# Performance work log

Measured on AMD Instinct MI355X. Metric: run time of the kernel, lower is better.

Reference implementation:

```python
"""Hybrid bidirectional encoder trunk (DEPTH layers) applied to two request groups with shared weights.
Each layer: RMSNorm + adaLN shift/scale from the conditioning vector -> one combined input projection whose
columns are partitioned among three parallel token mixers
  A: differential attention (two softmax maps per head, difference weights the values, learned lambda),
  B: 2-D neighbourhood attention over the (ROWS x GRID_W) token grid with a learned relative-position bias,
  C: dilated sliding-window attention, three head groups with (window, dilation) pairs, outputs mixed by
     their softmax denominators,
each branch multiplied by its own SiLU gate path, projected to D_MODEL, merged by per-channel sigmoid gates,
one output projection, adaLN-gated residual.
Inputs : x_prompt (BATCH, SEQ, D_MODEL), x_sample (DEC_BATCH, DEC_SEQ, D_MODEL),
         c_prompt (BATCH, D_MODEL), c_sample (DEC_BATCH, D_MODEL), per-layer weights stacked on a DEPTH axis.
Outputs: (y_prompt (BATCH, SEQ, D_MODEL), y_sample (DEC_BATCH, DEC_SEQ, D_MODEL)).
"""
import math
import jax, jax.numpy as jnp
from jax import lax

D_MODEL = 1024
BATCH = 4
SEQ = 4096
DEPTH = 2
DEC_BATCH = 32
DEC_SEQ = 2048

GRID_W = 64
N_BRANCH = 3
BRANCH_WIDTH = D_MODEL // 2
ROPE_THETA = 10000.0
EPS = 1e-6
NEG = -1e30
A_QK_DIM = 64
A_V_DIM = 2 * A_QK_DIM
A_HEADS = BRANCH_WIDTH // A_V_DIM
A_QK_WIDTH = 2 * A_HEADS * A_QK_DIM
Q_BLOCK = 128
B_HEAD_DIM = 64
B_HEADS = BRANCH_WIDTH // B_HEAD_DIM
NA_KH = 8
NA_KW = 16
C_GROUPS = ((128, 1), (512, 4), (2048, 16))
C_HEAD_DIM = 128
C_HEADS_PER_GROUP = BRANCH_WIDTH // C_HEAD_DIM
C_HEADS = len(C_GROUPS) * C_HEADS_PER_GROUP
C_QKV_WIDTH = C_HEADS * C_HEAD_DIM
C_QBLOCK = 64
COL_A_Q = 0
COL_A_K = COL_A_Q + A_QK_WIDTH
COL_A_V = COL_A_K + A_QK_WIDTH
COL_B_Q = COL_A_V + BRANCH_WIDTH
COL_B_K = COL_B_Q + BRANCH_WIDTH
COL_B_V = COL_B_K + BRANCH_WIDTH
COL_C_Q = COL_B_V + BRANCH_WIDTH
COL_C_K = COL_C_Q + C_QKV_WIDTH
COL_C_V = COL_C_K + C_QKV_WIDTH
COL_Z = COL_C_V + C_QKV_WIDTH
COL_G = COL_Z + N_BRANCH * BRANCH_WIDTH
IN_WIDTH = COL_G + N_BRANCH * D_MODEL


def rms_norm(x, g):
    xf = x.astype(jnp.float32)
    y = xf * lax.rsqrt(jnp.mean(xf * xf, axis=-1, keepdims=True) + EPS) * g.astype(jnp.float32)
    return y.astype(x.dtype)


def rope_tables(S, d):
    inv = ROPE_THETA ** (-jnp.arange(0, d, 2, dtype=jnp.float32) / d)
    ang = jnp.arange(S, dtype=jnp.float32)[:, None] * inv[None, :]
    return jnp.cos(ang), jnp.sin(ang)


def apply_rope(x, cos, sin):
    half = x.shape[-1] // 2
    xf = x.astype(jnp.float32)
    x1, x2 = xf[..., :half], xf[..., half:]
    return jnp.concatenate([x1 * cos - x2 * sin, x2 * cos + x1 * sin], axis=-1).astype(x.dtype)


def split_heads(t, n, d):
    B, S, _ = t.shape
    return t.reshape(B, S, n, d).transpose(0, 2, 1, 3)


def merge_heads(t):
    B, H, S, d = t.shape
    return t.transpose(0, 2, 1, 3).reshape(B, S, H * d)


def diff_attention(q, k, v, lam):
    B, H, _, S, dq = q.shape
    nblk = S // Q_BLOCK
    scale = dq ** -0.5
    q_blocks = q.reshape(B, H, 2, nblk, Q_BLOCK, dq).transpose(3, 0, 1, 2, 4, 5)

    def block(qb):
        s = jnp.einsum('bhmqd,bhmkd->bhmqk', qb, k).astype(jnp.float32) * scale
        p = jax.nn.softmax(s, axis=-1)
        w = p[:, :, 0] - lam * p[:, :, 1]
        return jnp.einsum('bhqk,bhkd->bhqd', w.astype(v.dtype), v)

    o = lax.map(block, q_blocks)
    return o.transpose(1, 2, 0, 3, 4).reshape(B, H, S, v.shape[-1])


def neighborhood_attention(q, k, v, rpb):
    B, H, S, d = q.shape
    rows = S // GRID_W
    kh = min(NA_KH, rows)
    scale = d ** -0.5
    q = q.reshape(B, H, rows, GRID_W, d)
    k = k.reshape(B, H, rows, GRID_W, d)
    v = v.reshape(B, H, rows, GRID_W, d)
    qc = jnp.arange(GRID_W)
    kc = jnp.arange(GRID_W)
    cs = jnp.clip(qc - NA_KW // 2, 0, GRID_W - NA_KW)
    col_ok = (kc[None, :] >= cs[:, None]) & (kc[None, :] < cs[:, None] + NA_KW)
    col_off = jnp.clip(kc[None, :] - qc[:, None], -(NA_KW - 1), NA_KW - 1) + NA_KW - 1
    rpb_cols = rpb.astype(jnp.float32)[:, :, col_off]

    def row(r):
        rs = jnp.clip(r - kh // 2, 0, rows - kh)
        qr = lax.dynamic_index_in_dim(q, r, axis=2, keepdims=False)
        kr = lax.dynamic_slice_in_dim(k, rs, kh, axis=2)
        vr = lax.dynamic_slice_in_dim(v, rs, kh, axis=2)
        row_off = rs + jnp.arange(kh) - r + NA_KH - 1
        bias = rpb_cols[:, row_off].transpose(0, 2, 1, 3)
        s = jnp.einsum('bhqd,bhrkd->bhqrk', qr, kr).astype(jnp.float32) * scale + bias[None]
        s = jnp.where(col_ok[:, None, :], s, NEG)
        p = jax.nn.softmax(s, axis=(-2, -1))
        return jnp.einsum('bhqrk,bhrkd->bhqd', p.astype(v.dtype), vr)

    o = lax.map(row, jnp.arange(rows))
    return o.transpose(1, 2, 0, 3, 4).reshape(B, H, S, d)


def dilated_group(q, k, v, window, dil):
    B, H, S, d = q.shape
    L = S // dil
    hw = window // (2 * dil)
    scale = d ** -0.5

    def sub(t):
        return t.reshape(B, H, L, dil, d).transpose(0, 1, 3, 2, 4)

    qs, ks, vs = sub(q), sub(k), sub(v)
    nb = -(-L // C_QBLOCK)
    Lp = nb * C_QBLOCK
    span = C_QBLOCK + 2 * hw
    qs = jnp.pad(qs, ((0, 0), (0, 0), (0, 0), (0, Lp - L), (0, 0)))
    kv_pad = ((0, 0), (0, 0), (0, 0), (hw, Lp - L + hw), (0, 0))
    ks = jnp.pad(ks, kv_pad)
    vs = jnp.pad(vs, kv_pad)
    qi = jnp.arange(C_QBLOCK)
    kj = jnp.arange(span)
    band = jnp.abs(kj[None, :] - hw - qi[:, None]) <= hw

    def blk(b):
        start = b * C_QBLOCK
        q_b = lax.dynamic_slice_in_dim(qs, start, C_QBLOCK, axis=3)
        k_b = lax.dynamic_slice_in_dim(ks, start, span, axis=3)
        v_b = lax.dynamic_slice_in_dim(vs, start, span, axis=3)
        key_idx = start + kj - hw
        ok = band & ((key_idx >= 0) & (key_idx < L))[None, :]
        s = jnp.einsum('bhrqd,bhrkd->bhrqk', q_b, k_b).astype(jnp.float32) * scale
        s = jnp.where(ok, s, NEG)
        m = jnp.max(s, axis=-1, keepdims=True)
        e = jnp.exp(s - m)
        den = jnp.sum(e, axis=-1, keepdims=True)
        o = jnp.einsum('bhrqk,bhrkd->bhrqd', (e / den).astype(v_b.dtype), v_b)
        return o, (m + jnp.log(den))[..., 0]

    o, lse = lax.map(blk, jnp.arange(nb))
    o = o.transpose(1, 2, 3, 0, 4, 5).reshape(B, H, dil, Lp, d)[:, :, :, :L]
    lse = lse.transpose(1, 2, 3, 0, 4).reshape(B, H, dil, Lp)[:, :, :, :L]
    o = o.transpose(0, 1, 3, 2, 4).reshape(B, H, S, d)
    lse = lse.transpose(0, 1, 3, 2).reshape(B, H, S)
    return o, lse


def dilated_mixture(q, k, v):
    outs, lses = [], []
    for g, (window, dil) in enumerate(C_GROUPS):
        sl = slice(g * C_HEADS_PER_GROUP, (g + 1) * C_HEADS_PER_GROUP)
        o, lse = dilated_group(q[:, sl], k[:, sl], v[:, sl], window, dil)
        outs.append(o)
        lses.append(lse)
    alpha = jax.nn.softmax(jnp.stack(lses, axis=0), axis=0)
    y = jnp.einsum('gbhs,gbhsd->bhsd', alpha, jnp.stack(outs, axis=0).astype(jnp.float32))
    return y.astype(q.dtype)


def encoder_layer(x, c, layer_idx, cos_a, sin_a, cos_c, sin_c, ln_g, w_ada, b_ada, w_in,
                  qn_a, kn_a, lam_q1, lam_k1, lam_q2, lam_k2, subln_a, qn_b, kn_b, rpb_b,
                  qn_c, kn_c, w_br, w_out):
    B, S, _ = x.shape
    mod = jax.nn.silu(c) @ w_ada + b_ada
    shift, scale, gate = jnp.split(mod, 3, axis=-1)
    h = rms_norm(x, ln_g) * (1.0 + scale[:, None, :]) + shift[:, None, :]

    def cols(lo, width):
        return h @ w_in[:, lo:lo + width]

    qa = cols(COL_A_Q, A_QK_WIDTH).reshape(B, S, A_HEADS, 2, A_QK_DIM).transpose(0, 2, 3, 1, 4)
    ka = cols(COL_A_K, A_QK_WIDTH).reshape(B, S, A_HEADS, 2, A_QK_DIM).transpose(0, 2, 3, 1, 4)
    va = split_heads(cols(COL_A_V, BRANCH_WIDTH), A_HEADS, A_V_DIM)
    qa = apply_rope(rms_norm(qa, qn_a), cos_a, sin_a)
    ka = apply_rope(rms_norm(ka, kn_a), cos_a, sin_a)
    lam_init = 0.8 - 0.6 * math.exp(-0.3 * layer_idx)
    f32 = jnp.float32
    lam = (jnp.exp(jnp.sum(lam_q1.astype(f32) * lam_k1.astype(f32)))
           - jnp.exp(jnp.sum(lam_q2.astype(f32) * lam_k2.astype(f32))) + lam_init)
    ya = diff_attention(qa, ka, va, lam)
    ya = merge_heads(rms_norm(ya, subln_a) * (1.0 - lam_init))

    qb = rms_norm(split_heads(cols(COL_B_Q, BRANCH_WIDTH), B_HEADS, B_HEAD_DIM), qn_b)
    kb = rms_norm(split_heads(cols(COL_B_K, BRANCH_WIDTH), B_HEADS, B_HEAD_DIM), kn_b)
    vb = split_heads(cols(COL_B_V, BRANCH_WIDTH), B_HEADS, B_HEAD_DIM)
    yb = merge_heads(neighborhood_attention(qb, kb, vb, rpb_b))

    qc = apply_rope(rms_norm(split_heads(cols(COL_C_Q, C_QKV_WIDTH), C_HEADS, C_HEAD_DIM), qn_c), cos_c, sin_c)
    kc = apply_rope(rms_norm(split_heads(cols(COL_C_K, C_QKV_WIDTH), C_HEADS, C_HEAD_DIM), kn_c), cos_c, sin_c)
    vc = split_heads(cols(COL_C_V, C_QKV_WIDTH), C_HEADS, C_HEAD_DIM)
    yc = merge_heads(dilated_mixture(qc, kc, vc))

    merged = None
    for i, y_i in enumerate((ya, yb, yc)):
        z = cols(COL_Z + i * BRANCH_WIDTH, BRANCH_WIDTH)
        g = cols(COL_G + i * D_MODEL, D_MODEL)
        u = jax.nn.sigmoid(g) * ((y_i * jax.nn.silu(z)) @ w_br[i])
        merged = u if merged is None else merged + u
    out = merged @ w_out
    return x + gate[:, None, :] * out


def setup_inputs(seed: int = 0) -> dict:
    key = jax.random.key(seed)
    ks = jax.random.split(key, 22)
    f32 = jnp.float32

    def nrm(k, shape, s):
        return jax.random.normal(k, shape, f32) * s

    def gain(k, shape):
        return 1.0 + 0.02 * jax.random.normal(k, shape, f32)

    return {
        'x_prompt': nrm(ks[0], (BATCH, SEQ, D_MODEL), 1.0),
        'x_sample': nrm(ks[1], (DEC_BATCH, DEC_SEQ, D_MODEL), 1.0),
        'c_prompt': nrm(ks[2], (BATCH, D_MODEL), 1.0),
        'c_sample': nrm(ks[3], (DEC_BATCH, D_MODEL), 1.0),
        'ln_g': gain(ks[4], (DEPTH, D_MODEL)),
        'w_ada': nrm(ks[5], (DEPTH, D_MODEL, 3 * D_MODEL), D_MODEL ** -0.5),
        'b_ada': nrm(ks[6], (DEPTH, 3 * D_MODEL), 0.02),
        'w_in': nrm(ks[7], (DEPTH, D_MODEL, IN_WIDTH), D_MODEL ** -0.5),
        'qn_a': gain(ks[8], (DEPTH, A_QK_DIM)),
        'kn_a': gain(ks[9], (DEPTH, A_QK_DIM)),
        'lam_q1': nrm(ks[10], (DEPTH, A_QK_DIM), 0.1),
        'lam_k1': nrm(ks[11], (DEPTH, A_QK_DIM), 0.1),
        'lam_q2': nrm(ks[12], (DEPTH, A_QK_DIM), 0.1),
        'lam_k2': nrm(ks[13], (DEPTH, A_QK_DIM), 0.1),
        'subln_a': gain(ks[14], (DEPTH, A_V_DIM)),
        'qn_b': gain(ks[15], (DEPTH, B_HEAD_DIM)),
        'kn_b': gain(ks[16], (DEPTH, B_HEAD_DIM)),
        'rpb_b': nrm(ks[17], (DEPTH, B_HEADS, 2 * NA_KH - 1, 2 * NA_KW - 1), 0.1),
        'qn_c': gain(ks[18], (DEPTH, C_HEAD_DIM)),
        'kn_c': gain(ks[19], (DEPTH, C_HEAD_DIM)),
        'w_br': nrm(ks[20], (DEPTH, N_BRANCH, BRANCH_WIDTH, D_MODEL), BRANCH_WIDTH ** -0.5),
        'w_out': nrm(ks[21], (DEPTH, D_MODEL, D_MODEL), D_MODEL ** -0.5),
    }


def reference(x_prompt, x_sample, c_prompt, c_sample, ln_g, w_ada, b_ada, w_in, qn_a, kn_a,
              lam_q1, lam_k1, lam_q2, lam_k2, subln_a, qn_b, kn_b, rpb_b, qn_c, kn_c, w_br, w_out):
    def run(x, c):
        S = x.shape[1]
        cos_a, sin_a = rope_tables(S, A_QK_DIM)
        cos_c, sin_c = rope_tables(S, C_HEAD_DIM)
        for l in range(DEPTH):
            x = encoder_layer(x, c, l, cos_a, sin_a, cos_c, sin_c, ln_g[l], w_ada[l], b_ada[l], w_in[l],
                              qn_a[l], kn_a[l], lam_q1[l], lam_k1[l], lam_q2[l], lam_k2[l], subln_a[l],
                              qn_b[l], kn_b[l], rpb_b[l], qn_c[l], kn_c[l], w_br[l], w_out[l])
        return x

    y_prompt = run(x_prompt, c_prompt)
    y_sample = run(x_sample, c_sample)
    return (y_prompt, y_sample)
```

## Files before the change

### kernel.hip

```cpp
#include <hip/hip_runtime.h>
#include <hip/hip_cooperative_groups.h>
#include <cstdio>
#include <cstdint>
namespace cg = cooperative_groups;
__device__ __forceinline__ int otid() { int t = threadIdx.x; asm volatile("" : "+v"(t)); return t; }
namespace pg8 {
#define PG8_LAS __attribute__((address_space(3)))
typedef unsigned short bf16_t;
typedef short bf16x8 __attribute__((ext_vector_type(8)));
typedef float f32x4 __attribute__((ext_vector_type(4)));
typedef unsigned u32x4 __attribute__((ext_vector_type(4)));
constexpr int BM = 256, BK = 64, HALF = 128, HTB = HALF * BK * 2  , STAGE_BYTES = 8 * HTB, NXCD = 8, WGM = 8;

__host__ __device__ __forceinline__ int lds_byte(int r, int c) { const int st = (r >> 4) * 2 + (c >> 5), rr = r & 15, cc = c & 31, ob = rr * 64 + cc * 2; return st * 1024 + (ob ^ (((ob >> 9) & 1) << 5)); }
__host__ __device__ __forceinline__ void stage_rc(int b, int& R, int& C) { const int st = b / 1024, sb = b % 1024, swz = sb ^ (((sb >> 9) & 1) << 5); R = (st >> 1) * 16 + swz / 64; C = (st & 1) * 32 + (swz % 64) / 2; }
__host__ __device__ __forceinline__ int perm32(int rho) { const int n = rho >> 4, i = rho & 15; return 8 * (i >> 2) + 4 * n + (i & 3); }

struct Unit { int pm, pn; };
struct Gemm { const bf16_t* A; const bf16_t* Bt; int M, N, K; };

struct StaticOrder {
    int nM, nN, nwg, G, c;
    __host__ __device__ void init(int M, int N, int G_, int c_) { nM = M / BM; nN = N / BM; nwg = nM * nN; G = G_; c = c_; }
    __host__ __device__ bool next(int i, Unit& u) const {
        const long L = (long)i * G + c; if (L >= nwg) return false;
        int wgid = (int)L; { const int q = nwg / NXCD, r = nwg % NXCD, xcd = wgid % NXCD, off = wgid / NXCD; wgid = (xcd < r ? xcd * (q + 1) : r * (q + 1) + (xcd - r) * q) + off; }
        const int nig = WGM * nN, gid = wgid / nig, fm = gid * WGM, gsz = (nM - fm) < WGM ? (nM - fm) : WGM;
        u.pm = fm + ((wgid % nig) % gsz); u.pn = (wgid % nig) / gsz; return true;
    }
    __device__ __forceinline__ void a_ready(const Unit&) const {}
    __device__ __forceinline__ void done(const Unit&) const {}
};

__device__ __forceinline__ unsigned cvt_pk_bf16(float lo, float hi) { unsigned r; asm volatile("v_cvt_pk_bf16_f32 %0, %1, %2" : "=v"(r) : "v"(lo), "v"(hi)); return r; }

template <class Epi, class Sched, bool ALIGN_EPI = false, bool SP2 = false>
__device__ __forceinline__ void gemm_phase(PG8_LAS unsigned char* lds, const Gemm g, const Sched& S, const Epi& E) {
    const int tid = otid(), wid = __builtin_amdgcn_readfirstlane(tid >> 6), lane = tid & 63, wr = wid >> 2, wc = wid & 3, fr = lane & 15, fq = lane >> 4;
    const int K = g.K, nt = K / BK;
    unsigned voffA[2], voffB[2];
#pragma unroll
    for (int i = 0; i < 2; ++i) { int R, C; stage_rc(tid * 16 + i * 8192, R, C); const int Rb = Epi::PERM ? ((R & ~31) + perm32(R & 31)) : R;
        voffA[i] = (unsigned)(R * K + C) * 2u; voffB[i] = (unsigned)(Rb * K + C) * 2u; }
    const size_t kstep = (size_t)(BK * 2);
    const size_t hstep = (size_t)HALF * K * 2;
    const size_t tstep = 2 * hstep;
    const unsigned ldsw = (unsigned)wid * 1024u;
    const int aoff = lds_byte(wr * 64 + fr, fq * 8), boff = lds_byte(wc * 32 + fr, fq * 8);
#define PG8_SA(b, h) (((b) * 2 + (h)) * HTB)
#define PG8_SB(b, h) ((4 + (b) * 2 + (h)) * HTB)
#define PG8_STAGE(bufoff, gbase, voff) do { _Pragma("unroll") for (int _i = 0; _i < 2; ++_i) \
        __builtin_amdgcn_global_load_lds((const unsigned*)((const char*)(gbase) + (voff)[_i]), (PG8_LAS unsigned*)(lds + (bufoff) + ldsw + _i * 8192), 16, 0, 0); } while (0)
#define PG8_LDA(dst, b, h) do { _Pragma("unroll") for (int m = 0; m < 4; ++m) _Pragma("unroll") for (int k = 0; k < 2; ++k) dst[m][k] = *(const PG8_LAS bf16x8*)(lds + PG8_SA(b, h) + aoff + m * 2048 + k * 1024); } while (0)
#define PG8_LDB(dst, b, h) do { _Pragma("unroll") for (int n = 0; n < 2; ++n) _Pragma("unroll") for (int k = 0; k < 2; ++k) dst[n][k] = *(const PG8_LAS bf16x8*)(lds + PG8_SB(b, h) + boff + n * 2048 + k * 1024); } while (0)
#define PG8_MMA(ai, bj, At, Bt) do { __builtin_amdgcn_s_setprio(1); _Pragma("unroll") for (int m = 0; m < 4; ++m) _Pragma("unroll") for (int n = 0; n < 2; ++n) _Pragma("unroll") for (int k = 0; k < 2; ++k) \
        acc[ai][bj][m][n] = __builtin_amdgcn_mfma_f32_16x16x32_bf16(Bt[n][k], At[m][k], acc[ai][bj][m][n], 0, 0, 0); __builtin_amdgcn_s_setprio(0); } while (0)
#define PG8_WAIT_V(n) asm volatile("s_waitcnt vmcnt(" #n ")" ::: "memory")
#define PG8_WAIT_L(n) asm volatile("s_waitcnt lgkmcnt(" #n ")" ::: "memory")
#define PG8_BAR __builtin_amdgcn_s_barrier()
#define PG8_SCHED __builtin_amdgcn_sched_barrier(0)
    Unit cur, nxt; int ui = 0;
    if (!S.next(0, cur)) return;
    f32x4 acc[2][2][4][2];
#pragma unroll
    for (int a = 0; a < 2; ++a)
#pragma unroll
        for (int b = 0; b < 2; ++b)
#pragma unroll
            for (int m = 0; m < 4; ++m)
#pragma unroll
                for (int n = 0; n < 2; ++n) acc[a][b][m][n] = (f32x4){0.f, 0.f, 0.f, 0.f};
    bf16x8 At[4][2], B0[2][2], B1[2][2];
    const char* cA = (const char*)g.A + (size_t)cur.pm * tstep; const char* cB = (const char*)g.Bt + (size_t)cur.pn * tstep;
    S.a_ready(cur);
    if constexpr (SP2) {
        PG8_STAGE(PG8_SB(0, 0), cB, voffB); PG8_STAGE(PG8_SB(0, 1), cB + hstep, voffB); PG8_STAGE(PG8_SA(0, 0), cA, voffA); PG8_STAGE(PG8_SA(0, 1), cA + hstep, voffA);
        if (wr == 1) PG8_BAR;
        PG8_WAIT_V(2); PG8_BAR;
        PG8_STAGE(PG8_SB(1, 0), cB + kstep, voffB); PG8_STAGE(PG8_SA(1, 0), cA + kstep, voffA); PG8_STAGE(PG8_SB(1, 1), cB + hstep + kstep, voffB);
        PG8_WAIT_V(6); PG8_BAR;
    } else {
        PG8_STAGE(PG8_SB(0, 0), cB, voffB); PG8_STAGE(PG8_SA(0, 0), cA, voffA); PG8_STAGE(PG8_SB(0, 1), cB + hstep, voffB); PG8_STAGE(PG8_SA(0, 1), cA + hstep, voffA);
        if (wr == 1) PG8_BAR;
        PG8_WAIT_V(4); PG8_BAR;
        PG8_STAGE(PG8_SB(1, 0), cB + kstep, voffB); PG8_STAGE(PG8_SA(1, 0), cA + kstep, voffA); PG8_STAGE(PG8_SB(1, 1), cB + hstep + kstep, voffB);
        PG8_WAIT_V(6); PG8_BAR;
    }
    for (;;) {
        const bool has_next = S.next(ui + 1, nxt);
        const char* nA = has_next ? (const char*)g.A + (size_t)nxt.pm * tstep : cA; const char* nB = has_next ? (const char*)g.Bt + (size_t)nxt.pn * tstep : cB;
        for (int t = 0; t < nt; t += 2) {
            const bool last = (t == nt - 2);
            const char* a1 = cA + (size_t)(t + 1) * kstep;
            const char* a2 = last ? nA : cA + (size_t)(t + 2) * kstep; const char* b2 = last ? nB : cB + (size_t)(t + 2) * kstep;
            const char* a3 = a2 + kstep; const char* b3 = b2 + kstep;
            if (last && has_next) S.a_ready(nxt);
            if constexpr (SP2) {
            PG8_LDB(B0, 0, 0); PG8_LDB(B1, 0, 1); PG8_SCHED; PG8_LDA(At, 0, 0); PG8_STAGE(PG8_SA(1, 1), a1 + hstep, voffA);
            PG8_WAIT_V(8); PG8_WAIT_L(0); PG8_BAR; PG8_MMA(0, 0, At, B0); PG8_MMA(0, 1, At, B1); PG8_BAR; PG8_SCHED;
            PG8_LDA(At, 0, 1); PG8_STAGE(PG8_SB(0, 0), b2, voffB); PG8_STAGE(PG8_SB(0, 1), b2 + hstep, voffB); PG8_STAGE(PG8_SA(0, 0), a2, voffA);
            PG8_WAIT_V(8); PG8_WAIT_L(0); PG8_BAR; PG8_MMA(1, 0, At, B0); PG8_MMA(1, 1, At, B1); PG8_BAR; PG8_SCHED;
            PG8_LDB(B0, 1, 0); PG8_LDB(B1, 1, 1); PG8_SCHED; PG8_LDA(At, 1, 0); PG8_STAGE(PG8_SA(0, 1), a2 + hstep, voffA);
            PG8_WAIT_V(8); PG8_WAIT_L(0); PG8_BAR; PG8_MMA(0, 0, At, B0); PG8_MMA(0, 1, At, B1); PG8_BAR; PG8_SCHED;
            PG8_LDA(At, 1, 1); PG8_STAGE(PG8_SB(1, 0), b3, voffB); PG8_STAGE(PG8_SB(1, 1), b3 + hstep, voffB); PG8_STAGE(PG8_SA(1, 0), a3, voffA);
            PG8_WAIT_V(8); PG8_WAIT_L(0); PG8_BAR; PG8_MMA(1, 0, At, B0); PG8_MMA(1, 1, At, B1); PG8_BAR; PG8_SCHED;
            } else {
            PG8_LDB(B0, 0, 0); PG8_SCHED; PG8_LDA(At, 0, 0); PG8_STAGE(PG8_SA(1, 1), a1 + hstep, voffA);
            PG8_WAIT_L(8); PG8_BAR; PG8_WAIT_L(0); PG8_MMA(0, 0, At, B0); PG8_BAR; PG8_SCHED;
            PG8_LDB(B1, 0, 1); PG8_STAGE(PG8_SB(0, 0), b2, voffB);
            PG8_BAR; PG8_WAIT_L(0); PG8_MMA(0, 1, At, B1); PG8_BAR;
            PG8_LDA(At, 0, 1); PG8_STAGE(PG8_SA(0, 0), a2, voffA);
            PG8_BAR; PG8_WAIT_L(0); PG8_MMA(1, 0, At, B0); PG8_BAR; PG8_SCHED;
            PG8_STAGE(PG8_SB(0, 1), b2 + hstep, voffB);
            PG8_WAIT_V(6); PG8_BAR; PG8_MMA(1, 1, At, B1); PG8_BAR;
            PG8_LDB(B0, 1, 0); PG8_SCHED; PG8_LDA(At, 1, 0); PG8_STAGE(PG8_SA(0, 1), a2 + hstep, voffA);
            PG8_WAIT_L(8); PG8_BAR; PG8_WAIT_L(0); PG8_MMA(0, 0, At, B0); PG8_BAR; PG8_SCHED;
            PG8_LDB(B1, 1, 1); PG8_STAGE(PG8_SB(1, 0), b3, voffB);
            PG8_BAR; PG8_WAIT_L(0); PG8_MMA(0, 1, At, B1); PG8_BAR;
            PG8_LDA(At, 1, 1); PG8_STAGE(PG8_SA(1, 0), a3, voffA);
            PG8_BAR; PG8_WAIT_L(0); PG8_MMA(1, 0, At, B0); PG8_BAR; PG8_SCHED;
            PG8_STAGE(PG8_SB(1, 1), b3 + hstep, voffB);
            PG8_WAIT_V(6); PG8_BAR; PG8_MMA(1, 1, At, B1); PG8_BAR;
            }
        }
        if constexpr (ALIGN_EPI) { if (wr == 0) PG8_BAR; }
        if constexpr (!Epi::AFTER_DRAIN) { E(acc, cur, wr, wc, fr, fq); S.done(cur); }
        if (!has_next) break;
#pragma unroll
        for (int a = 0; a < 2; ++a)
#pragma unroll
            for (int b = 0; b < 2; ++b)
#pragma unroll
                for (int m = 0; m < 4; ++m)
#pragma unroll
                    for (int n = 0; n < 2; ++n) acc[a][b][m][n] = (f32x4){0.f, 0.f, 0.f, 0.f};
        cur = nxt; cA = nA; cB = nB; ++ui;
        if constexpr (ALIGN_EPI) { if (wr == 1) PG8_BAR; }
    }
    PG8_WAIT_V(0);
    if constexpr (!ALIGN_EPI) { if (wr == 0) PG8_BAR; }
    PG8_BAR;
    if constexpr (Epi::AFTER_DRAIN) { E.fused(acc, cur, wr, wc, fr, fq, lds, wid, lane); S.done(cur); }
#undef PG8_SA
#undef PG8_SB
#undef PG8_STAGE
#undef PG8_LDA
#undef PG8_LDB
#undef PG8_MMA
#undef PG8_WAIT_V
#undef PG8_WAIT_L
#undef PG8_BAR
#undef PG8_SCHED
}
}

#define LAS __attribute__((address_space(3)))
#ifndef PH_MASK
#define PH_MASK 0xFFF
#endif
#ifndef DUP_PH
#define DUP_PH -1
#endif
typedef unsigned short bf16_t;
typedef short bf16x8 __attribute__((ext_vector_type(8)));
typedef short s16x4 __attribute__((ext_vector_type(4)));
typedef short v4i16_t __attribute__((ext_vector_type(4)));
typedef float f32x2 __attribute__((ext_vector_type(2)));
typedef float f32x4 __attribute__((ext_vector_type(4)));
typedef float f32x16 __attribute__((ext_vector_type(16)));
typedef unsigned u32x2 __attribute__((ext_vector_type(2)));
typedef unsigned u32x4 __attribute__((ext_vector_type(4)));
typedef __bf16 bf16x2_t __attribute__((ext_vector_type(2)));

constexpr int DM = 1024, NIN = 12288, TC = 16384, NCHUNK = 5, NSEQ = 36, NTHR = 512;
constexpr int COL_A_Q = 0, COL_A_K = 512, COL_A_V = 1024, COL_B_Q = 1536, COL_B_K = 2048, COL_B_V = 2560, COL_C_Q = 3072, COL_C_K = 4608,
              COL_C_V = 6144, COL_Z = 7680, COL_G = 9216;
constexpr float EPS = 1e-6f, LOG2E = 1.4426950408889634f, NEGBIG = -1e30f;

constexpr size_t WS_WIN = 0;
constexpr size_t WS_WBR = WS_WIN + 2ull * NIN * DM * 2;
constexpr size_t WS_WOUT = WS_WBR + 2ull * 3072 * 512 * 2;
constexpr size_t WS_MOD = WS_WOUT + 2ull * DM * DM * 2;
constexpr size_t WS_COSA = WS_MOD + 2ull * NSEQ * 3072 * 4;
constexpr size_t WS_SINA = WS_COSA + 4096ull * 32 * 4;
constexpr size_t WS_COSC = WS_SINA + 4096ull * 32 * 4;
constexpr size_t WS_SINC = WS_COSC + 4096ull * 64 * 4;
constexpr size_t WS_LAM = WS_SINC + 4096ull * 64 * 4;
constexpr size_t WS_GAIN = WS_LAM + 256;
constexpr size_t WS_BAR = WS_GAIN + 2 * 6 * 128 * 4;
constexpr size_t WS_H = WS_BAR + 16384;
constexpr size_t WS_P = WS_H + (size_t)TC * DM * 2;
constexpr size_t WS_T = WS_P + (size_t)TC * NIN * 2;
constexpr size_t WS_OC = WS_T + 3ull * TC * 512 * 2;
constexpr size_t WS_LSE = WS_OC + (size_t)TC * 1536 * 2;
constexpr size_t WS_MT = WS_LSE + (size_t)TC * 12 * 4;
constexpr size_t WS_MB = WS_MT + (size_t)TC * DM * 4;
constexpr size_t WS_END = WS_MB + (size_t)TC * DM * 2;

constexpr int LDS_BYTES = 159744;
constexpr int XCH_OFF = 131072;
constexpr int NPHASE = 1 + NCHUNK * 2 * 6;

struct Params { const float* in[22]; float* out; unsigned char* ws; int ph_lo, ph_hi; };

__device__ __forceinline__ unsigned pk2(float lo, float hi) { f32x2 v = {lo, hi}; bf16x2_t b = __builtin_convertvector(v, bf16x2_t); return __builtin_bit_cast(unsigned, b); }
__device__ __forceinline__ float bflo(unsigned u) { return __uint_as_float(u << 16); }
__device__ __forceinline__ float bfhi(unsigned u) { return __uint_as_float(u & 0xffff0000u); }
__device__ __forceinline__ float wave_sum(float v) {
#pragma unroll
    for (int o = 32; o >= 1; o >>= 1) v += __shfl_xor(v, o);
    return v;
}
__device__ __forceinline__ float fast_exp2(float x) { return __builtin_amdgcn_exp2f(x); }
__device__ __forceinline__ float sigmoidf_(float x) { return __builtin_amdgcn_rcpf(1.f + __builtin_amdgcn_exp2f(x * -1.4426950408889634f)); }
__device__ __forceinline__ float siluf_(float x) { return x * sigmoidf_(x); }

__host__ __device__ __forceinline__ int tile_type(int pn) {
    if (pn < 4) return 1; if (pn < 6) return 0; if (pn < 10) return 2; if (pn < 12) return 0; if (pn < 24) return 3; if (pn < 30) return 0; if (pn < 36) return 4; return 5;
}
__device__ __forceinline__ int phys_row(int col) {
    const int pn = col >> 8, lc = col & 255, ty = tile_type(pn);
    if (ty == 1 || ty == 2) { const int wc = (lc >> 6) & 3, bj = (lc >> 5) & 1, rest = lc & 31; return (pn << 8) + 128 * bj + 32 * wc + rest; }
    if (ty == 3) { const int hh = lc >> 7, bj = (lc >> 6) & 1, w0 = (lc >> 5) & 1, rest = lc & 31; return (pn << 8) + 128 * bj + 32 * (2 * hh + w0) + rest; }
    return col;
}

__device__ __forceinline__ void transpose_item(const float* __restrict__ W, int K, int N, bf16_t* Bt, int kt, int nt, bool perm, LAS float* tile) {
    const int t = otid(), k0 = kt * 64, n0 = nt * 64;
#pragma unroll
    for (int i = 0; i < 8; ++i) { const int k = i * 8 + (t >> 6), n = t & 63; tile[k * 65 + n] = W[(size_t)(k0 + k) * N + n0 + n]; }
    __syncthreads();
    const int n = t >> 3, kk = (t & 7) * 8;
    u32x4 w;
    w.x = pk2(tile[(kk + 0) * 65 + n], tile[(kk + 1) * 65 + n]); w.y = pk2(tile[(kk + 2) * 65 + n], tile[(kk + 3) * 65 + n]);
    w.z = pk2(tile[(kk + 4) * 65 + n], tile[(kk + 5) * 65 + n]); w.w = pk2(tile[(kk + 6) * 65 + n], tile[(kk + 7) * 65 + n]);
    const int col = n0 + n, row = perm ? phys_row(col) : col;
    *(u32x4*)(Bt + (size_t)row * K + k0 + kk) = w;
    __syncthreads();
}

__device__ __forceinline__ void mod_item(const Params& p, int item, LAS float* sc) {
    const int l = item / 48, cb = item % 48, t = otid();
    const float* cp = p.in[2]; const float* cs = p.in[3];
    for (int i = t; i < NSEQ * 1024; i += NTHR) { const int s = i >> 10, k = i & 1023; const float c = (s < 4) ? cp[s * 1024 + k] : cs[(s - 4) * 1024 + k]; sc[i] = siluf_(c); }
    __syncthreads();
    const int col = t & 63, ks = t >> 6;
    const float* w = p.in[5] + (size_t)l * 1024 * 3072 + cb * 64 + col;
    float acc[NSEQ];
#pragma unroll
    for (int s = 0; s < NSEQ; ++s) acc[s] = 0.f;
    for (int k = ks * 128; k < ks * 128 + 128; ++k) {
        const float wv = w[(size_t)k * 3072];
#pragma unroll
        for (int s = 0; s < NSEQ; ++s) acc[s] += sc[s * 1024 + k] * wv;
    }
    __syncthreads();
#pragma unroll
    for (int s = 0; s < NSEQ; ++s) sc[(ks * NSEQ + s) * 64 + col] = acc[s];
    __syncthreads();
    float* mod = (float*)(p.ws + WS_MOD) + (size_t)l * NSEQ * 3072;
    const float* b = p.in[6] + (size_t)l * 3072;
    for (int i = t; i < NSEQ * 64; i += NTHR) {
        const int s = i >> 6, c = i & 63; float v = 0.f;
#pragma unroll
        for (int q = 0; q < 8; ++q) v += sc[(q * NSEQ + s) * 64 + c];
        mod[s * 3072 + cb * 64 + c] = v + b[cb * 64 + c];
    }
    __syncthreads();
}

__device__ __forceinline__ void phase_pre(const Params& p, LAS unsigned char* lds) {
    LAS float* scr = (LAS float*)lds;
    const int G = gridDim.x, bid = blockIdx.x, t = otid();
    constexpr int N_MOD = 96, N_WIN = 16 * 192, N_WBR = 3 * 8 * 16, N_WOUT = 16 * 16, PER_L = N_WIN + N_WBR + N_WOUT;
    for (int item = bid; item < N_MOD + 2 * PER_L; item += G) {
        if (item < N_MOD) { mod_item(p, item, scr); continue; }
        int it = item - N_MOD; const int l = it / PER_L; it -= l * PER_L;
        if (it < N_WIN) { transpose_item(p.in[7] + (size_t)l * DM * NIN, DM, NIN, (bf16_t*)(p.ws + WS_WIN) + (size_t)l * NIN * DM, it & 15, it >> 4, true, scr); }
        else if (it < N_WIN + N_WBR) { it -= N_WIN; const int br = it >> 7, r = it & 127;
            transpose_item(p.in[20] + ((size_t)l * 3 + br) * 512 * 1024, 512, 1024, (bf16_t*)(p.ws + WS_WBR) + ((size_t)l * 3 + br) * 1024 * 512, r & 7, r >> 3, false, scr); }
        else { it -= N_WIN + N_WBR; transpose_item(p.in[21] + (size_t)l * DM * DM, DM, DM, (bf16_t*)(p.ws + WS_WOUT) + (size_t)l * DM * DM, it & 15, it >> 4, false, scr); }
    }
    const int gt = bid * NTHR + t, gn = G * NTHR;
    float* cosA = (float*)(p.ws + WS_COSA); float* sinA = (float*)(p.ws + WS_SINA); float* cosC = (float*)(p.ws + WS_COSC); float* sinC = (float*)(p.ws + WS_SINC);
    for (int i = gt; i < 4096 * 96; i += gn) {
        int pos, j; float inv; float* cd; float* sd;
        if (i < 4096 * 32) { pos = i >> 5; j = i & 31; inv = exp2f(-(float)j * (13.287712379549449f / 32.f)); cd = cosA + i; sd = sinA + i; }
        else { const int i2 = i - 4096 * 32; pos = i2 >> 6; j = i2 & 63; inv = exp2f(-(float)j * (13.287712379549449f / 64.f)); cd = cosC + i2; sd = sinC + i2; }
        double x = (double)pos * (double)inv * 0.15915494309189535;
        x -= floor(x);
        const float r = (float)(x * 6.283185307179586);
        *cd = __cosf(r); *sd = __sinf(r);
    }
    if (bid == 1) {
        float* gt = (float*)(p.ws + WS_GAIN);
        for (int i = t; i < 2 * 6 * 128; i += NTHR) {
            const int l = i / 768, w = (i % 768) >> 7, d = i & 127; float v = 0.f;
            if (w == 0) { if (d < 64) v = p.in[8][l * 64 + d]; } else if (w == 1) { if (d < 64) v = p.in[9][l * 64 + d]; }
            else if (w == 2) { if (d < 64) v = p.in[15][l * 64 + d]; } else if (w == 3) { if (d < 64) v = p.in[16][l * 64 + d]; }
            else if (w == 4) v = p.in[18][l * 128 + d]; else v = p.in[19][l * 128 + d];
            gt[i] = v;
        }
    }
    if (bid == 0 && t < 2) {
        const int l = t; float a = 0.f, b = 0.f;
        for (int i = 0; i < 64; ++i) { a += p.in[10][l * 64 + i] * p.in[11][l * 64 + i]; b += p.in[12][l * 64 + i] * p.in[13][l * 64 + i]; }
        const float lam_init = 0.8f - 0.6f * expf(-0.3f * (float)l);
        float* L = (float*)(p.ws + WS_LAM);
        L[l] = expf(a) - expf(b) + lam_init; L[2 + l] = 1.f - lam_init;
    }
}

__device__ __forceinline__ void phase_h(const float* __restrict__ xin, const float* __restrict__ lng, const float* __restrict__ mod_l, int seq0, int slog, bf16_t* H) {
    const int wave = otid() >> 6, lane = otid() & 63;
    for (int row = blockIdx.x * 8 + wave; row < TC; row += gridDim.x * 8) {
        const float* xr = xin + (size_t)row * DM;
        f32x4 v[4]; float ss = 0.f;
#pragma unroll
        for (int j = 0; j < 4; ++j) { v[j] = *(const f32x4*)(xr + j * 256 + lane * 4); ss += v[j][0] * v[j][0] + v[j][1] * v[j][1] + v[j][2] * v[j][2] + v[j][3] * v[j][3]; }
        ss = wave_sum(ss);
        const float rstd = rsqrtf(ss * (1.f / 1024.f) + EPS);
        const float* md = mod_l + (size_t)(seq0 + (row >> slog)) * 3072;
#pragma unroll
        for (int j = 0; j < 4; ++j) {
            const int col = j * 256 + lane * 4;
            const f32x4 g = *(const f32x4*)(lng + col), sh = *(const f32x4*)(md + col), sc = *(const f32x4*)(md + 1024 + col);
            const f32x4 h = v[j] * rstd * g * (sc + 1.0f) + sh;
            u32x2 o; o.x = pk2(h[0], h[1]); o.y = pk2(h[2], h[3]);
            *(u32x2*)(H + (size_t)row * DM + col) = o;
        }
    }
}

__device__ __forceinline__ u32x4 pack8(const f32x4& a, const f32x4& b) { u32x4 w; w.x = pk2(a[0], a[1]); w.y = pk2(a[2], a[3]); w.z = pk2(b[0], b[1]); w.w = pk2(b[2], b[3]); return w; }
__device__ __forceinline__ float dot4(const f32x4& a) { return a[0] * a[0] + a[1] * a[1] + a[2] * a[2] + a[3] * a[3]; }

struct EpiIn {
    static constexpr bool PERM = true, AFTER_DRAIN = false;
    bf16_t* P; const float* cosA; const float* sinA; const float* cosC; const float* sinC;
    const float* gtab; int smask; LAS float* xch;
    __device__ __forceinline__ static void piece(f32x4 a, f32x4 b, float rs, const float* glo, const float* ghi, const float* cp, const float* sp, bool rope, u32x2& pa, u32x2& pb) {
        a = a * rs * *(const f32x4*)glo; b = b * rs * *(const f32x4*)ghi;
        if (rope) { const f32x4 c = *(const f32x4*)cp, sn = *(const f32x4*)sp; const f32x4 na = a * c - b * sn, nb = b * c + a * sn; a = na; b = nb; }
        pa.x = pk2(a[0], a[1]); pa.y = pk2(a[2], a[3]); pb.x = pk2(b[0], b[1]); pb.y = pk2(b[2], b[3]);
    }
    __device__ __forceinline__ void operator()(const f32x4 (&acc)[2][2][4][2], const pg8::Unit& u, int wr, int wc, int fr, int fq) const {
        const int pn = u.pn, ty = tile_type(pn);
        const int rl0 = wr * 64 + fr;
        const size_t rowg0 = (size_t)u.pm * 256 + rl0;
        if (ty == 1 || ty == 2) {
            const bool isq = (ty == 1) ? (pn < 2) : (pn < 8);
            const float* g = gtab + ((ty == 1 ? 0 : 2) + (isq ? 0 : 1)) * 128 + 8 * fq;
            const float qs = isq ? 0.125f * LOG2E : 1.f;
            bf16_t* pb = P + rowg0 * NIN + pn * 256 + 64 * wc + 8 * fq;
#pragma unroll
            for (int ai = 0; ai < 2; ++ai)
#pragma unroll
                for (int m = 0; m < 4; ++m) {
                    float ss = dot4(acc[ai][0][m][0]) + dot4(acc[ai][0][m][1]) + dot4(acc[ai][1][m][0]) + dot4(acc[ai][1][m][1]);
                    ss += __shfl_xor(ss, 16); ss += __shfl_xor(ss, 32);
                    const float rs = rsqrtf(ss * (1.f / 64.f) + EPS) * qs;
                    const int roff = ai * 128 + m * 16;
                    const int pos = (int)((rowg0 + roff) & (size_t)smask);
                    const float* cp = cosA + pos * 32 + 8 * fq; const float* sp = sinA + pos * 32 + 8 * fq;
                    u32x2 pa0, pb0, pa1, pb1;
                    piece(acc[ai][0][m][0], acc[ai][1][m][0], rs, g, g + 32, cp, sp, ty == 1, pa0, pb0);
                    piece(acc[ai][0][m][1], acc[ai][1][m][1], rs, g + 4, g + 36, cp + 4, sp + 4, ty == 1, pa1, pb1);
                    *(u32x4*)(pb + (size_t)roff * NIN) = (u32x4){pa0.x, pa0.y, pa1.x, pa1.y};
                    *(u32x4*)(pb + (size_t)roff * NIN + 32) = (u32x4){pb0.x, pb0.y, pb1.x, pb1.y};
                    __builtin_amdgcn_sched_barrier(0);
                }
        } else if (ty == 3) {
            const bool isq = pn < 18;
            const float qs = isq ? 0.08838834764831845f * LOG2E : 1.f;
            const int hh = wc >> 1, w0 = wc & 1;
#pragma unroll
            for (int ai = 0; ai < 2; ++ai)
#pragma unroll
                for (int m = 0; m < 4; ++m) {
                    float ss = dot4(acc[ai][0][m][0]) + dot4(acc[ai][0][m][1]) + dot4(acc[ai][1][m][0]) + dot4(acc[ai][1][m][1]);
                    ss += __shfl_xor(ss, 16); ss += __shfl_xor(ss, 32);
                    if (fq == 0) xch[(ai * 128 + m * 16 + rl0) * 4 + wc] = ss;
                    __builtin_amdgcn_sched_barrier(0);
                }
            __syncthreads();
            const int dlo = 32 * w0 + 8 * fq;
            const float* g = gtab + (isq ? 4 : 5) * 128 + dlo;
            bf16_t* pb = P + rowg0 * NIN + pn * 256 + 128 * hh + dlo;
#pragma unroll
            for (int ai = 0; ai < 2; ++ai)
#pragma unroll
                for (int m = 0; m < 4; ++m) {
                    const int roff = ai * 128 + m * 16;
                    const f32x2 t2 = *(LAS const f32x2*)(xch + (roff + rl0) * 4 + 2 * hh);
                    const float rs = rsqrtf((t2[0] + t2[1]) * (1.f / 128.f) + EPS) * qs;
                    const int pos = (int)((rowg0 + roff) & (size_t)smask);
                    const float* cp = cosC + pos * 64 + dlo; const float* sp = sinC + pos * 64 + dlo;
                    u32x2 pa0, pb0, pa1, pb1;
                    piece(acc[ai][0][m][0], acc[ai][1][m][0], rs, g, g + 64, cp, sp, true, pa0, pb0);
                    piece(acc[ai][0][m][1], acc[ai][1][m][1], rs, g + 4, g + 68, cp + 4, sp + 4, true, pa1, pb1);
                    *(u32x4*)(pb + (size_t)roff * NIN) = (u32x4){pa0.x, pa0.y, pa1.x, pa1.y};
                    *(u32x4*)(pb + (size_t)roff * NIN + 64) = (u32x4){pb0.x, pb0.y, pb1.x, pb1.y};
                    __builtin_amdgcn_sched_barrier(0);
                }
        } else {
            bf16_t* pb = P + rowg0 * NIN + pn * 256 + 32 * wc + 8 * fq;
#pragma unroll
            for (int ai = 0; ai < 2; ++ai)
#pragma unroll
                for (int m = 0; m < 4; ++m)
#pragma unroll
                    for (int bj = 0; bj < 2; ++bj) {
                        f32x4 v0 = acc[ai][bj][m][0], v1 = acc[ai][bj][m][1];
                        if (ty == 4) {
#pragma unroll
                            for (int e = 0; e < 4; ++e) { v0[e] = siluf_(v0[e]); v1[e] = siluf_(v1[e]); }
                        } else if (ty == 5) {
#pragma unroll
                            for (int e = 0; e < 4; ++e) { v0[e] = sigmoidf_(v0[e]); v1[e] = sigmoidf_(v1[e]); }
                        }
                        *(u32x4*)(pb + (size_t)(ai * 128 + m * 16) * NIN + bj * 128) = pack8(v0, v1);
                        __builtin_amdgcn_sched_barrier(0);
                    }
        }
    }
};

struct BrOrder {
    int G, c;
    __device__ __forceinline__ bool next(int i, pg8::Unit& u) const {
        const int tk = i / 3, br = i - 3 * tk, tile = c + tk * G; if (tile >= 256) return false;
        u.pm = (tile >> 2) + br * 64; u.pn = (tile & 3) + br * 4; return true;
    }
    __device__ __forceinline__ void a_ready(const pg8::Unit&) const {}
    __device__ __forceinline__ void done(const pg8::Unit&) const {}
};

struct EpiBr {
    static constexpr bool PERM = true, AFTER_DRAIN = false;
    const bf16_t* P; float* MT; bf16_t* MB;
    __device__ __forceinline__ void operator()(const f32x4 (&acc)[2][2][4][2], const pg8::Unit& u, int wr, int wc, int fr, int fq) const {
        const int br = u.pm >> 6, pm = u.pm & 63, pn = u.pn & 3;
        const size_t row0 = (size_t)pm * 256 + wr * 64 + fr; const int col0 = pn * 256 + 32 * wc + 8 * fq;
#pragma unroll
        for (int ai = 0; ai < 2; ++ai)
#pragma unroll
            for (int m = 0; m < 4; ++m)
#pragma unroll
                for (int bj = 0; bj < 2; ++bj) {
                    const size_t row = row0 + ai * 128 + m * 16; const int col = col0 + bj * 128;
                    const u32x4 sg = *(const u32x4*)(P + row * NIN + COL_G + br * 1024 + col);
                    f32x4 v0 = acc[ai][bj][m][0], v1 = acc[ai][bj][m][1];
                    v0[0] *= bflo(sg.x); v0[1] *= bfhi(sg.x); v0[2] *= bflo(sg.y); v0[3] *= bfhi(sg.y);
                    v1[0] *= bflo(sg.z); v1[1] *= bfhi(sg.z); v1[2] *= bflo(sg.w); v1[3] *= bfhi(sg.w);
                    float* mt = MT + row * DM + col;
                    if (br > 0) { v0 += *(const f32x4*)mt; v1 += *(const f32x4*)(mt + 4); }
                    if (br < 2) { *(f32x4*)mt = v0; *(f32x4*)(mt + 4) = v1; }
                    else *(u32x4*)(MB + row * DM + col) = pack8(v0, v1);
                }
    }
};

struct EpiOut {
    static constexpr bool PERM = true, AFTER_DRAIN = false;
    const float* xin; float* xout; const float* mod_l; int seq0, slog;
    __device__ __forceinline__ void operator()(const f32x4 (&acc)[2][2][4][2], const pg8::Unit& u, int wr, int wc, int fr, int fq) const {
        const size_t row0 = (size_t)u.pm * 256 + wr * 64 + fr; const int col0 = u.pn * 256 + 32 * wc + 8 * fq;
#pragma unroll
        for (int ai = 0; ai < 2; ++ai)
#pragma unroll
            for (int m = 0; m < 4; ++m) {
                const size_t row = row0 + ai * 128 + m * 16;
                const float* gt = mod_l + (size_t)(seq0 + (int)(row >> slog)) * 3072 + 2048;
#pragma unroll
                for (int bj = 0; bj < 2; ++bj) {
                    const int col = col0 + bj * 128;
                    const f32x4 g0 = *(const f32x4*)(gt + col), g1 = *(const f32x4*)(gt + col + 4);
                    const f32x4 x0 = *(const f32x4*)(xin + row * DM + col), x1 = *(const f32x4*)(xin + row * DM + col + 4);
                    *(f32x4*)(xout + row * DM + col) = x0 + g0 * acc[ai][bj][m][0];
                    *(f32x4*)(xout + row * DM + col + 4) = x1 + g1 * acc[ai][bj][m][1];
                }
            }
    }
};

struct AttnCtx { const bf16_t* P; bf16_t* T; bf16_t* OC; float* LSE; const float* subln; const float* rpb; float lam, oml; int S, slog; };

__device__ __forceinline__ int crow(int i, int h) { return (i & 3) + 8 * (i >> 2) + 4 * h; }
__device__ __forceinline__ s16x4 vtr(LAS const unsigned char* p) { return __builtin_bit_cast(s16x4, __builtin_amdgcn_ds_read_tr16_b64_v4i16((LAS v4i16_t*)p)); }
#define MFMA32(a, b, c) __builtin_amdgcn_mfma_f32_32x32x16_bf16((a), (b), (c), 0, 0, 0)

template <int DQK, int DV, int MODE>
__device__ __forceinline__ void attn_item(LAS unsigned char* lds, int item, const AttnCtx& cx) {
    constexpr int KP = DQK * 2 + 16, VP = DV * 2 + 64, KBY = 64 * KP, VBY = 64 * VP, HB = KBY + VBY;
    constexpr int NQF = DQK / 16, NDV = DV / 32, NKP = DQK / 32, NVP = DV / 32, KPR = DQK / 8, VPR = DV / 8;
    static_assert(4 * HB + 4096 <= LDS_BYTES, "attention LDS");
    const int tid = otid(), lane = tid & 63, wave = __builtin_amdgcn_readfirstlane(tid >> 6), hf = wave >> 2, wq = wave & 3, r = lane & 31, h = lane >> 5, th = tid & 255;
    const int S = cx.S, slog = cx.slog;
    const bf16_t* __restrict__ P = cx.P;
    int head, tok0, seqbase, qcol, kcol, vcol, ntiles, qtok;
    int na_rows = 0, na_rs0 = 0, na_rq = 0, na_cq = 0, na_rsq = 0, na_csq = 0;
    int c_dlog = 0, c_rho = 0, c_l0 = 0, c_L = 0, c_lq = 0;
    if (MODE == 0) {
        head = item & 3; tok0 = (item >> 2) * 128; seqbase = tok0 & ~(S - 1);
        qcol = COL_A_Q + head * 128 + hf * 64; kcol = COL_A_K + head * 128 + hf * 64; vcol = COL_A_V + head * 128; ntiles = S >> 6;
        qtok = tok0 + 32 * wq + r;
    } else if (MODE == 1) {
        const int unit = item * 2 + hf; head = unit & 7; tok0 = (unit >> 3) * 128; seqbase = tok0 & ~(S - 1);
        qcol = COL_B_Q + head * 64; kcol = COL_B_K + head * 64; vcol = COL_B_V + head * 64; ntiles = 9;
        qtok = tok0 + 32 * wq + r;
        na_rows = S >> 6; const int r0 = (tok0 - seqbase) >> 6; na_rs0 = min(max(r0 - 4, 0), na_rows - 8);
        na_rq = r0 + (wq >> 1); na_cq = 32 * (wq & 1) + r; na_rsq = min(max(na_rq - 4, 0), na_rows - 8); na_csq = min(max(na_cq - 8, 0), 48);
    } else {
        const int unit = item * 2 + hf; head = unit % 12; const int blk = unit / 12; tok0 = blk * 128; seqbase = tok0 & ~(S - 1);
        qcol = COL_C_Q + head * 128; kcol = COL_C_K + head * 128; vcol = COL_C_V + head * 128; ntiles = 4;
        c_dlog = 2 * (head >> 2); const int b = (tok0 - seqbase) >> 7; c_rho = b & ((1 << c_dlog) - 1); c_l0 = (b >> c_dlog) * 128; c_L = S >> c_dlog;
        c_lq = c_l0 + 32 * wq + r; qtok = seqbase + (c_lq << c_dlog) + c_rho;
    }
    auto ktok = [&](int j, int kr) -> int {
        if (MODE == 0) return seqbase + 64 * j + kr;
        if (MODE == 1) return seqbase + min(na_rs0 + j, na_rows - 1) * 64 + kr;
        const int lk = min(max(c_l0 - 64 + 64 * j + kr, 0), c_L - 1); return seqbase + (lk << c_dlog) + c_rho;
    };
    const bool loadV = !(MODE == 0 && hf == 1);
    u32x4 kreg[NKP], vreg[NVP];
    auto gload = [&](int j) {
#pragma unroll
        for (int i = 0; i < NKP; ++i) { const int pid = th + 256 * i, row = pid / KPR, cp = pid % KPR; kreg[i] = *(const u32x4*)(P + (size_t)ktok(j, row) * NIN + kcol + cp * 8); }
        if (loadV) {
#pragma unroll
            for (int i = 0; i < NVP; ++i) { const int pid = th + 256 * i, row = pid / VPR, cp = pid % VPR; vreg[i] = *(const u32x4*)(P + (size_t)ktok(j, row) * NIN + vcol + cp * 8); }
        }
    };
    auto lstore = [&](int b) {
        LAS unsigned char* base = lds + (b * 2 + hf) * HB;
#pragma unroll
        for (int i = 0; i < NKP; ++i) { const int pid = th + 256 * i, row = pid / KPR, cp = pid % KPR; *(LAS u32x4*)(base + row * KP + cp * 16) = kreg[i]; }
        if (loadV) {
#pragma unroll
            for (int i = 0; i < NVP; ++i) { const int pid = th + 256 * i, row = pid / VPR, cp = pid % VPR; *(LAS u32x4*)(base + KBY + row * VP + cp * 16) = vreg[i]; }
        }
    };
    LAS float* biasL = (LAS float*)(lds + 4 * HB) + hf * 512;
    gload(0);
    bf16x8 qf[NQF];
#pragma unroll
    for (int ks = 0; ks < NQF; ++ks) qf[ks] = *(const bf16x8*)(P + (size_t)qtok * NIN + qcol + 16 * ks + 8 * h);
    if (MODE == 1) { for (int i = th; i < 465; i += 256) biasL[i] = cx.rpb[head * 465 + i] * LOG2E; }
    lstore(0);
    f32x16 O[NDV];
#pragma unroll
    for (int d = 0; d < NDV; ++d)
#pragma unroll
        for (int i = 0; i < 16; ++i) O[d][i] = 0.f;
    float mrun = NEGBIG, lrun = 0.f;
    __syncthreads();
    const int q4 = (lane & 15) >> 2, p4 = lane & 3, rblk = (lane >> 4) & 1;
    for (int j = 0; j < ntiles; ++j) {
        if (j + 1 < ntiles) gload(j + 1);
        bool active = true;
        if (MODE == 1) { const int rk = na_rs0 + j; active = (rk >= na_rsq) && (rk < na_rsq + 8); }
        if (MODE == 2) { const int lk0 = c_l0 - 64 + 64 * j; active = ((wq < 2) ? (j <= 2) : (j >= 1)) && (lk0 + 63 >= 0) && (lk0 < c_L); }
        if (active) {
            LAS const unsigned char* Kb = lds + ((j & 1) * 2 + hf) * HB;
            LAS const unsigned char* Vb = lds + ((j & 1) * 2 + (MODE == 0 ? 0 : hf)) * HB + KBY;
            f32x16 s0, s1;
#pragma unroll
            for (int i = 0; i < 16; ++i) { s0[i] = 0.f; s1[i] = 0.f; }
#pragma unroll
            for (int ks = 0; ks < NQF; ++ks) {
                const bf16x8 k0 = *(LAS const bf16x8*)(Kb + r * KP + (16 * ks + 8 * h) * 2);
                const bf16x8 k1 = *(LAS const bf16x8*)(Kb + (32 + r) * KP + (16 * ks + 8 * h) * 2);
                s0 = MFMA32(k0, qf[ks], s0); s1 = MFMA32(k1, qf[ks], s1);
            }
            if (MODE == 1) {
                const int rk = na_rs0 + j; const int bbase = (rk - na_rq + 7) * 31 + 15 - na_cq;
#pragma unroll
                for (int i = 0; i < 16; ++i) {
                    const int ck0 = crow(i, h), ck1 = ck0 + 32;
                    const bool v0 = (ck0 >= na_csq) && (ck0 < na_csq + 16), v1 = (ck1 >= na_csq) && (ck1 < na_csq + 16);
                    const float b0 = biasL[v0 ? bbase + ck0 : 0], b1 = biasL[v1 ? bbase + ck1 : 0];
                    s0[i] = v0 ? s0[i] + b0 : NEGBIG; s1[i] = v1 ? s1[i] + b1 : NEGBIG;
                }
            }
            if (MODE == 2) {
                const int lk0 = c_l0 - 64 + 64 * j;
#pragma unroll
                for (int i = 0; i < 16; ++i) {
                    const int lka = lk0 + crow(i, h), lkb = lka + 32;
                    const bool v0 = (lka >= 0) && (lka < c_L) && (abs(lka - c_lq) <= 64), v1 = (lkb >= 0) && (lkb < c_L) && (abs(lkb - c_lq) <= 64);
                    s0[i] = v0 ? s0[i] : NEGBIG; s1[i] = v1 ? s1[i] : NEGBIG;
                }
            }
            float mx = fmaxf(s0[0], s1[0]);
#pragma unroll
            for (int i = 1; i < 16; ++i) mx = fmaxf(mx, fmaxf(s0[i], s1[i]));
            mx = fmaxf(mx, __shfl_xor(mx, 32));
            const float mn = fmaxf(mrun, mx), alpha = fast_exp2(mrun - mn);
            mrun = mn;
            float ps = 0.f;
#pragma unroll
            for (int i = 0; i < 16; ++i) { s0[i] = fast_exp2(s0[i] - mn); s1[i] = fast_exp2(s1[i] - mn); ps += s0[i] + s1[i]; }
            lrun = lrun * alpha + ps;
#pragma unroll
            for (int d = 0; d < NDV; ++d)
#pragma unroll
                for (int i = 0; i < 16; ++i) O[d][i] *= alpha;
            bf16x8 pa[2][2];
            { u32x4 w;
              w.x = pk2(s0[0], s0[1]); w.y = pk2(s0[2], s0[3]); w.z = pk2(s0[4], s0[5]); w.w = pk2(s0[6], s0[7]); pa[0][0] = __builtin_bit_cast(bf16x8, w);
              w.x = pk2(s0[8], s0[9]); w.y = pk2(s0[10], s0[11]); w.z = pk2(s0[12], s0[13]); w.w = pk2(s0[14], s0[15]); pa[0][1] = __builtin_bit_cast(bf16x8, w);
              w.x = pk2(s1[0], s1[1]); w.y = pk2(s1[2], s1[3]); w.z = pk2(s1[4], s1[5]); w.w = pk2(s1[6], s1[7]); pa[1][0] = __builtin_bit_cast(bf16x8, w);
              w.x = pk2(s1[8], s1[9]); w.y = pk2(s1[10], s1[11]); w.z = pk2(s1[12], s1[13]); w.w = pk2(s1[14], s1[15]); pa[1][1] = __builtin_bit_cast(bf16x8, w); }
            LAS const unsigned char* vl = Vb + (4 * h + q4) * VP + (16 * rblk + 4 * p4) * 2;
#pragma unroll
            for (int d = 0; d < NDV; ++d)
#pragma unroll
                for (int t = 0; t < 2; ++t)
#pragma unroll
                    for (int sp = 0; sp < 2; ++sp) {
                        const s16x4 lo = vtr(vl + (32 * t + 16 * sp) * VP + d * 64);
                        const s16x4 hi = vtr(vl + (32 * t + 16 * sp + 8) * VP + d * 64);
                        const bf16x8 vf = __builtin_shufflevector(lo, hi, 0, 1, 2, 3, 4, 5, 6, 7);
                        O[d] = MFMA32(vf, pa[t][sp], O[d]);
                    }
        }
        if (j + 1 < ntiles) lstore((j + 1) & 1);
        __syncthreads();
    }
    const float lt = lrun + __shfl_xor(lrun, 32);
    const float inv = 1.f / lt;
    if (MODE == 0) {
        LAS float* X = (LAS float*)lds;
        if (hf == 1) {
#pragma unroll
            for (int d = 0; d < NDV; ++d)
#pragma unroll
                for (int g4 = 0; g4 < 4; ++g4) {
                    f32x4 v = {O[d][4 * g4] * inv, O[d][4 * g4 + 1] * inv, O[d][4 * g4 + 2] * inv, O[d][4 * g4 + 3] * inv};
                    *(LAS f32x4*)(X + (32 * wq + r) * 132 + 32 * d + 8 * g4 + 4 * h) = v;
                }
        }
        __syncthreads();
        if (hf == 0) {
            float ss = 0.f;
#pragma unroll
            for (int d = 0; d < NDV; ++d)
#pragma unroll
                for (int g4 = 0; g4 < 4; ++g4) {
                    const f32x4 o2 = *(LAS const f32x4*)(X + (32 * wq + r) * 132 + 32 * d + 8 * g4 + 4 * h);
#pragma unroll
                    for (int e = 0; e < 4; ++e) { const float o = O[d][4 * g4 + e] * inv - cx.lam * o2[e]; O[d][4 * g4 + e] = o; ss += o * o; }
                }
            ss += __shfl_xor(ss, 32);
            const float rstd = rsqrtf(ss * (1.f / 128.f) + EPS) * cx.oml;
#pragma unroll
            for (int d = 0; d < NDV; ++d)
#pragma unroll
                for (int g4 = 0; g4 < 4; ++g4) {
                    const int dv = 32 * d + 8 * g4 + 4 * h;
                    const f32x4 gn = *(const f32x4*)(cx.subln + dv);
                    const u32x2 sz = *(const u32x2*)(P + (size_t)qtok * NIN + COL_Z + head * 128 + dv);
                    u32x2 o;
                    o.x = pk2(O[d][4 * g4] * rstd * gn[0] * bflo(sz.x), O[d][4 * g4 + 1] * rstd * gn[1] * bfhi(sz.x));
                    o.y = pk2(O[d][4 * g4 + 2] * rstd * gn[2] * bflo(sz.y), O[d][4 * g4 + 3] * rstd * gn[3] * bfhi(sz.y));
                    *(u32x2*)(cx.T + (size_t)qtok * 512 + head * 128 + dv) = o;
                }
        }
        __syncthreads();
    } else if (MODE == 1) {
#pragma unroll
        for (int d = 0; d < NDV; ++d)
#pragma unroll
            for (int g4 = 0; g4 < 4; ++g4) {
                const int dv = 32 * d + 8 * g4 + 4 * h;
                const u32x2 sz = *(const u32x2*)(P + (size_t)qtok * NIN + COL_Z + 512 + head * 64 + dv);
                u32x2 o;
                o.x = pk2(O[d][4 * g4] * inv * bflo(sz.x), O[d][4 * g4 + 1] * inv * bfhi(sz.x));
                o.y = pk2(O[d][4 * g4 + 2] * inv * bflo(sz.y), O[d][4 * g4 + 3] * inv * bfhi(sz.y));
                *(u32x2*)(cx.T + (size_t)TC * 512 + (size_t)qtok * 512 + head * 64 + dv) = o;
            }
    } else {
#pragma unroll
        for (int d = 0; d < NDV; ++d)
#pragma unroll
            for (int g4 = 0; g4 < 4; ++g4) {
                const int dv = 32 * d + 8 * g4 + 4 * h;
                u32x2 o; o.x = pk2(O[d][4 * g4] * inv, O[d][4 * g4 + 1] * inv); o.y = pk2(O[d][4 * g4 + 2] * inv, O[d][4 * g4 + 3] * inv);
                *(u32x2*)(cx.OC + (size_t)qtok * 1536 + head * 128 + dv) = o;
            }
        if (h == 0) cx.LSE[(size_t)qtok * 12 + head] = mrun + __log2f(lt);
    }
}

constexpr int N_ITEM_A = (TC / 128) * 4, N_ITEM_B = (TC / 128) * 8 / 2, N_ITEM_C = (TC / 128) * 12 / 2;
__device__ __forceinline__ void phase_attn(LAS unsigned char* lds, const AttnCtx& cx) {
    const int G = gridDim.x, c = blockIdx.x;
    for (int rep = 0; rep < (DUP_PH == 20 ? 2 : 1); ++rep)
    if (PH_MASK & 8) for (int it = c; it < N_ITEM_A; it += G) attn_item<64, 128, 0>(lds, it, cx);
    for (int rep = 0; rep < (DUP_PH == 21 ? 2 : 1); ++rep)
    if (PH_MASK & 16) for (int it = c; it < N_ITEM_C; it += G) attn_item<128, 128, 2>(lds, it, cx);
    for (int rep = 0; rep < (DUP_PH == 22 ? 2 : 1); ++rep)
    if (PH_MASK & 32) for (int it = c; it < N_ITEM_B; it += G) attn_item<64, 64, 1>(lds, it, cx);
}

__device__ __forceinline__ void phase_cmix(const bf16_t* __restrict__ P, const bf16_t* __restrict__ OC, const float* __restrict__ LSE, bf16_t* T2) {
    for (int idx = blockIdx.x * NTHR + otid(); idx < TC * 64; idx += gridDim.x * NTHR) {
        const int tok = idx >> 6, c8 = idx & 63, hh = c8 >> 4, dv = (c8 & 15) * 8;
        const float l0 = LSE[(size_t)tok * 12 + hh], l1 = LSE[(size_t)tok * 12 + 4 + hh], l2 = LSE[(size_t)tok * 12 + 8 + hh];
        const float mx = fmaxf(l0, fmaxf(l1, l2));
        float w0 = fast_exp2(l0 - mx), w1 = fast_exp2(l1 - mx), w2 = fast_exp2(l2 - mx);
        const float iw = 1.f / (w0 + w1 + w2); w0 *= iw; w1 *= iw; w2 *= iw;
        const u32x4 a = *(const u32x4*)(OC + (size_t)tok * 1536 + hh * 128 + dv), b = *(const u32x4*)(OC + (size_t)tok * 1536 + (4 + hh) * 128 + dv),
                    c = *(const u32x4*)(OC + (size_t)tok * 1536 + (8 + hh) * 128 + dv), z = *(const u32x4*)(P + (size_t)tok * NIN + COL_Z + 1024 + hh * 128 + dv);
        u32x4 o;
        o.x = pk2((w0 * bflo(a.x) + w1 * bflo(b.x) + w2 * bflo(c.x)) * bflo(z.x), (w0 * bfhi(a.x) + w1 * bfhi(b.x) + w2 * bfhi(c.x)) * bfhi(z.x));
        o.y = pk2((w0 * bflo(a.y) + w1 * bflo(b.y) + w2 * bflo(c.y)) * bflo(z.y), (w0 * bfhi(a.y) + w1 * bfhi(b.y) + w2 * bfhi(c.y)) * bfhi(z.y));
        o.z = pk2((w0 * bflo(a.z) + w1 * bflo(b.z) + w2 * bflo(c.z)) * bflo(z.z), (w0 * bfhi(a.z) + w1 * bfhi(b.z) + w2 * bfhi(c.z)) * bfhi(z.z));
        o.w = pk2((w0 * bflo(a.w) + w1 * bflo(b.w) + w2 * bflo(c.w)) * bflo(z.w), (w0 * bfhi(a.w) + w1 * bfhi(b.w) + w2 * bfhi(c.w)) * bfhi(z.w));
        *(u32x4*)(T2 + (size_t)tok * 512 + hh * 128 + dv) = o;
    }
}

#define XB_TMO      128
#define XB_XCNT(j)  (256  + 64 * (j))
#define XB_XSUB(j)  (1280 + 64 * (j))
#define XB_XGEN(j)  (2304 + 64 * (j))
#define XB_TOP      3328
#define XB_TOPGEN   3392
#define XCD_BAR_WORDS 3456
#define XB_SPIN_CAP (1u << 18)

__device__ __forceinline__ unsigned xb_ld(unsigned* p)              { return __hip_atomic_load(p, __ATOMIC_RELAXED, __HIP_MEMORY_SCOPE_AGENT); }
__device__ __forceinline__ unsigned xb_add(unsigned* p, unsigned v) { return __hip_atomic_fetch_add(p, v, __ATOMIC_RELAXED, __HIP_MEMORY_SCOPE_AGENT); }
__device__ __forceinline__ unsigned xb_xcc_id() { return (unsigned)__builtin_amdgcn_s_getreg((3 << 11) | 20) & 0xFu; }
#define XB_SPIN(cond, bar) do { unsigned _sp = 0; while (cond) { __builtin_amdgcn_s_sleep(1); \
    if ((++_sp & 255u) == 0u) { if (xb_ld(&(bar)[XB_TMO])) break; if (_sp > XB_SPIN_CAP) { atomicAdd(&(bar)[XB_TMO], 1u); break; } } } } while (0)

struct XcdBarrier {
    unsigned* bar; unsigned x;
    volatile LAS unsigned* st;
};

__device__ __forceinline__ XcdBarrier xcd_barrier_post(unsigned* bar, volatile LAS unsigned* st) {
    XcdBarrier b; b.bar = bar; b.x = xb_xcc_id(); b.st = st;
    if (threadIdx.x == 0) (void)xb_add(&bar[XB_XCNT(b.x)], 1u);
    return b;
}
__device__ __forceinline__ void xcd_barrier_complete(unsigned* bar, unsigned x, unsigned& nloc, unsigned& nx) {
    const unsigned G = gridDim.x * gridDim.y * gridDim.z;
    unsigned sum, cnt, mine, sp = 0u;
    for (;;) {
        sum = 0u; cnt = 0u; mine = 0u;
#pragma unroll
        for (unsigned j = 0; j < 16; ++j) { const unsigned c = xb_ld(&bar[XB_XCNT(j)]); sum += c; cnt += (c > 0u) ? 1u : 0u; mine = (j == x) ? c : mine; }
        if (sum == G) break;
        __builtin_amdgcn_s_sleep(1);
        if ((++sp & 255u) == 0u) { if (xb_ld(&bar[XB_TMO])) break; if (sp > XB_SPIN_CAP) { atomicAdd(&bar[XB_TMO], 1u); break; } }
    }
    nloc = mine > 0u ? mine : 1u; nx = cnt > 0u ? cnt : 1u;
}

__device__ __forceinline__ void xcd_barrier(const XcdBarrier& b) {
    asm volatile("s_waitcnt vmcnt(0)" ::: "memory");
    __syncthreads();
    if (threadIdx.x == 0) {
        unsigned* bar = b.bar;
        __builtin_amdgcn_s_waitcnt(0);
        unsigned nloc = b.st[0], nx = b.st[1];
        if (nloc == 0u) { xcd_barrier_complete(bar, b.x, nloc, nx); b.st[0] = nloc; b.st[1] = nx; }
        const unsigned old = xb_add(&bar[XB_XSUB(b.x)], 1u);
        const unsigned gen = old / nloc;
        if (old + 1u == (gen + 1u) * nloc) {
            __builtin_amdgcn_fence(__ATOMIC_RELEASE, "agent");
            asm volatile("s_waitcnt vmcnt(0)" ::: "memory");
            const unsigned og = xb_add(&bar[XB_TOP], 1u);
            const unsigned tg = og / nx;
            if (og + 1u == (tg + 1u) * nx) xb_add(&bar[XB_TOPGEN], 1u);
            else XB_SPIN(xb_ld(&bar[XB_TOPGEN]) == tg, bar);
            __builtin_amdgcn_fence(__ATOMIC_ACQUIRE, "agent");
            xb_add(&bar[XB_XGEN(b.x)], 1u);
            asm volatile("s_waitcnt vmcnt(0)" ::: "memory");
        } else {
            XB_SPIN(xb_ld(&bar[XB_XGEN(b.x)]) == gen, bar);
            __builtin_amdgcn_fence(__ATOMIC_ACQUIRE, "agent");
            asm volatile("s_waitcnt vmcnt(0)" ::: "memory");
        }
    }
    __syncthreads();
}

#ifndef ONE_LAUNCH
#define ONE_LAUNCH 1
#endif

__global__ void __launch_bounds__(NTHR, 2) mega(Params p) {
    extern __shared__ __attribute__((aligned(16))) unsigned char lds_raw[];
    LAS unsigned char* lds = (LAS unsigned char*)lds_raw;
    unsigned char* ws = p.ws;
    volatile LAS unsigned* bst = (volatile LAS unsigned*)(lds + LDS_BYTES - 16);
    if (threadIdx.x < 2) bst[threadIdx.x] = 0u;
    __syncthreads();
    XcdBarrier bar; bar.bar = (unsigned*)(ws + WS_BAR); bar.x = 0; bar.st = bst;
    if (p.ph_hi - p.ph_lo > 1) bar = xcd_barrier_post((unsigned*)(ws + WS_BAR), bst);
    for (int ph = p.ph_lo; ph < p.ph_hi; ++ph) {
        if (ph > p.ph_lo) { if (ph == 1) cg::this_grid().sync(); else xcd_barrier(bar); }
        if (ph == 0) { for (int rep = 0; rep < (DUP_PH == 30 ? 2 : 1); ++rep) { if (PH_MASK & 1) phase_pre(p, lds); } continue; }
        const int q = ph - 1, cl = q / 6, k = q - cl * 6, c = cl >> 1, l = cl & 1;
        const int S = (c == 0) ? 4096 : 2048, slog = (c == 0) ? 12 : 11, seq0 = (c == 0) ? 0 : 4 + (c - 1) * 8;
        const float* xin = (l == 0) ? ((c == 0) ? p.in[0] : p.in[1] + (size_t)(c - 1) * TC * DM) : p.out + (size_t)c * TC * DM;
        float* xout = p.out + (size_t)c * TC * DM;
        const float* mod_l = (const float*)(ws + WS_MOD) + (size_t)l * NSEQ * 3072;
        bf16_t* H = (bf16_t*)(ws + WS_H); bf16_t* P = (bf16_t*)(ws + WS_P); bf16_t* T = (bf16_t*)(ws + WS_T); bf16_t* OC = (bf16_t*)(ws + WS_OC);
        float* LSE = (float*)(ws + WS_LSE); float* MT = (float*)(ws + WS_MT); bf16_t* MB = (bf16_t*)(ws + WS_MB);
        const int nrep = (k == DUP_PH && (k != 5 || l == 0)) ? 2 : 1;
        for (int rep = 0; rep < nrep; ++rep)
        if (k == 0) {
            if (PH_MASK & 2) phase_h(xin, p.in[4] + l * DM, mod_l, seq0, slog, H);
        } else if (k == 1) {
            pg8::Gemm g{H, (const bf16_t*)(ws + WS_WIN) + (size_t)l * NIN * DM, TC, NIN, DM};
            pg8::StaticOrder So; So.init(TC, NIN, (int)gridDim.x, (int)blockIdx.x);
            EpiIn E{P, (const float*)(ws + WS_COSA), (const float*)(ws + WS_SINA), (const float*)(ws + WS_COSC), (const float*)(ws + WS_SINC),
                    (const float*)(ws + WS_GAIN) + l * 6 * 128, S - 1, (LAS float*)(lds + XCH_OFF)};
            if (PH_MASK & 4) pg8::gemm_phase<EpiIn, pg8::StaticOrder, true, true>(lds, g, So, E);
        } else if (k == 2) {
            const float* L = (const float*)(ws + WS_LAM);
            AttnCtx cx{P, T, OC, LSE, p.in[14] + l * 128, p.in[17] + (size_t)l * 8 * 465, L[l], L[2 + l], S, slog};
            phase_attn(lds, cx);
        } else if (k == 3) {
            if (PH_MASK & 64) phase_cmix(P, OC, LSE, T + (size_t)2 * TC * 512);
        } else if (k == 4) {
            pg8::Gemm g{T, (const bf16_t*)(ws + WS_WBR) + (size_t)l * 3072 * 512, 3 * TC, 3072, 512};
            BrOrder So{(int)gridDim.x, (int)blockIdx.x};
            EpiBr E{P, MT, MB};
            if (PH_MASK & 128) pg8::gemm_phase<EpiBr, BrOrder, true, true>(lds, g, So, E);
        } else {
            pg8::Gemm g{MB, (const bf16_t*)(ws + WS_WOUT) + (size_t)l * DM * DM, TC, DM, DM};
            pg8::StaticOrder So; So.init(TC, DM, (int)gridDim.x, (int)blockIdx.x);
            EpiOut E{xin, xout, mod_l, seq0, slog};
            if (PH_MASK & 256) pg8::gemm_phase<EpiOut, pg8::StaticOrder, true, true>(lds, g, So, E);
        }
    }
}

extern "C" void kernel_launch(void* const* d_in, const int* in_sizes, int n_in, void* d_out, int out_size, void* d_ws, size_t ws_size, hipStream_t stream) {
    static int grid = 0;
    if (grid == 0) {
        if (n_in != 22 || ws_size < WS_END) { fprintf(stderr, "kernel_launch: unexpected n_in %d / ws_size %zu (need %zu)\n", n_in, ws_size, (size_t)WS_END); grid = -1; return; }
        int dev = 0, cus = 0, per_cu = 0;
        (void)hipGetDevice(&dev); (void)hipDeviceGetAttribute(&cus, hipDeviceAttributeMultiprocessorCount, dev);
        if (hipFuncSetAttribute((const void*)mega, hipFuncAttributeMaxDynamicSharedMemorySize, LDS_BYTES) != hipSuccess) { fprintf(stderr, "kernel_launch: hipFuncSetAttribute failed\n"); grid = -1; return; }
        (void)hipOccupancyMaxActiveBlocksPerMultiprocessor(&per_cu, (const void*)mega, NTHR, LDS_BYTES);
        if (per_cu < 1) { fprintf(stderr, "kernel_launch: occupancy query says %d blocks per CU\n", per_cu); per_cu = 1; }
        (void)hipGetLastError();
        grid = cus;
    }
    if (grid < 0) return;
    Params p{};
    for (int i = 0; i < 22; ++i) p.in[i] = (const float*)d_in[i];
    p.out = (float*)d_out; p.ws = (unsigned char*)d_ws;
#if ONE_LAUNCH
    if (hipMemsetAsync((char*)d_ws + WS_BAR, 0, 16384, stream) != hipSuccess) { fprintf(stderr, "kernel_launch: memset failed\n"); return; }
    p.ph_lo = 0; p.ph_hi = NPHASE;
    void* args[] = {&p};
    hipError_t e = hipLaunchCooperativeKernel((const void*)mega, dim3(grid), dim3(NTHR), args, LDS_BYTES, stream);
    if (e != hipSuccess) fprintf(stderr, "cooperative launch failed: %s (grid %d)\n", hipGetErrorString(e), grid);
#else
    for (int ph = 0; ph < NPHASE; ++ph) {
        p.ph_lo = ph; p.ph_hi = ph + 1;
        hipLaunchKernelGGL(mega, dim3(grid), dim3(NTHR), LDS_BYTES, stream, p);
    }
#endif
}
```

Baseline: 10.34 ms.

## Process larger token chunks and fold norm into output-GEMM phase to cut barriers

Token chunks grow from five chunks of 16384 rows to three chunks of up to 32768 rows, which cuts the number of grid-wide phases and barriers. The RMSNorm/adaLN pass for the next chunk now runs right after the output GEMM in the same phase. Workspace buffers are aliased into P and T (branch-merge accumulators live inside P's columns, H reuses T), and the GEMM gains an lda stride so it can read A directly from P. Only the current layer's transposed weights are prepared, and the layer-1 transpose is deferred to a mid-run phase. This saves workspace and barrier overhead but raises per-phase footprint and makes the aliasing more intricate. The V loads in attention are also restructured into double-buffered issue.

Measured after the change: 10.08 ms. 1.03x faster.

```diff
diff --git a/kernel.hip b/kernel.hip
--- a/kernel.hip
+++ b/kernel.hip
@@ -17,7 +17,7 @@
 __host__ __device__ __forceinline__ int perm32(int rho) { const int n = rho >> 4, i = rho & 15; return 8 * (i >> 2) + 4 * n + (i & 3); }
 
 struct Unit { int pm, pn; };
-struct Gemm { const bf16_t* A; const bf16_t* Bt; int M, N, K; };
+struct Gemm { const bf16_t* A; const bf16_t* Bt; int M, N, K, lda; };
 
 struct StaticOrder {
     int nM, nN, nwg, G, c;
@@ -41,10 +41,11 @@
     unsigned voffA[2], voffB[2];
 #pragma unroll
     for (int i = 0; i < 2; ++i) { int R, C; stage_rc(tid * 16 + i * 8192, R, C); const int Rb = Epi::PERM ? ((R & ~31) + perm32(R & 31)) : R;
-        voffA[i] = (unsigned)(R * K + C) * 2u; voffB[i] = (unsigned)(Rb * K + C) * 2u; }
+        voffA[i] = (unsigned)(R * g.lda + C) * 2u; voffB[i] = (unsigned)(Rb * K + C) * 2u; }
     const size_t kstep = (size_t)(BK * 2);
     const size_t hstep = (size_t)HALF * K * 2;
     const size_t tstep = 2 * hstep;
+    const size_t hstepA = (size_t)HALF * g.lda * 2, tstepA = 2 * hstepA;
     const unsigned ldsw = (unsigned)wid * 1024u;
     const int aoff = lds_byte(wr * 64 + fr, fq * 8), boff = lds_byte(wc * 32 + fr, fq * 8);
 #define PG8_SA(b, h) (((b) * 2 + (h)) * HTB)
@@ -71,16 +72,16 @@
 #pragma unroll
                 for (int n = 0; n < 2; ++n) acc[a][b][m][n] = (f32x4){0.f, 0.f, 0.f, 0.f};
     bf16x8 At[4][2], B0[2][2], B1[2][2];
-    const char* cA = (const char*)g.A + (size_t)cur.pm * tstep; const char* cB = (const char*)g.Bt + (size_t)cur.pn * tstep;
+    const char* cA = (const char*)g.A + (size_t)cur.pm * tstepA; const char* cB = (const char*)g.Bt + (size_t)cur.pn * tstep;
     S.a_ready(cur);
     if constexpr (SP2) {
-        PG8_STAGE(PG8_SB(0, 0), cB, voffB); PG8_STAGE(PG8_SB(0, 1), cB + hstep, voffB); PG8_STAGE(PG8_SA(0, 0), cA, voffA); PG8_STAGE(PG8_SA(0, 1), cA + hstep, voffA);
+        PG8_STAGE(PG8_SB(0, 0), cB, voffB); PG8_STAGE(PG8_SB(0, 1), cB + hstep, voffB); PG8_STAGE(PG8_SA(0, 0), cA, voffA); PG8_STAGE(PG8_SA(0, 1), cA + hstepA, voffA);
         if (wr == 1) PG8_BAR;
         PG8_WAIT_V(2); PG8_BAR;
         PG8_STAGE(PG8_SB(1, 0), cB + kstep, voffB); PG8_STAGE(PG8_SA(1, 0), cA + kstep, voffA); PG8_STAGE(PG8_SB(1, 1), cB + hstep + kstep, voffB);
         PG8_WAIT_V(6); PG8_BAR;
     } else {
-        PG8_STAGE(PG8_SB(0, 0), cB, voffB); PG8_STAGE(PG8_SA(0, 0), cA, voffA); PG8_STAGE(PG8_SB(0, 1), cB + hstep, voffB); PG8_STAGE(PG8_SA(0, 1), cA + hstep, voffA);
+        PG8_STAGE(PG8_SB(0, 0), cB, voffB); PG8_STAGE(PG8_SA(0, 0), cA, voffA); PG8_STAGE(PG8_SB(0, 1), cB + hstep, voffB); PG8_STAGE(PG8_SA(0, 1), cA + hstepA, voffA);
         if (wr == 1) PG8_BAR;
         PG8_WAIT_V(4); PG8_BAR;
         PG8_STAGE(PG8_SB(1, 0), cB + kstep, voffB); PG8_STAGE(PG8_SA(1, 0), cA + kstep, voffA); PG8_STAGE(PG8_SB(1, 1), cB + hstep + kstep, voffB);
@@ -88,7 +89,7 @@
     }
     for (;;) {
         const bool has_next = S.next(ui + 1, nxt);
-        const char* nA = has_next ? (const char*)g.A + (size_t)nxt.pm * tstep : cA; const char* nB = has_next ? (const char*)g.Bt + (size_t)nxt.pn * tstep : cB;
+        const char* nA = has_next ? (const char*)g.A + (size_t)nxt.pm * tstepA : cA; const char* nB = has_next ? (const char*)g.Bt + (size_t)nxt.pn * tstep : cB;
         for (int t = 0; t < nt; t += 2) {
             const bool last = (t == nt - 2);
             const char* a1 = cA + (size_t)(t + 1) * kstep;
@@ -96,16 +97,16 @@
             const char* a3 = a2 + kstep; const char* b3 = b2 + kstep;
             if (last && has_next) S.a_ready(nxt);
             if constexpr (SP2) {
-            PG8_LDB(B0, 0, 0); PG8_LDB(B1, 0, 1); PG8_SCHED; PG8_LDA(At, 0, 0); PG8_STAGE(PG8_SA(1, 1), a1 + hstep, voffA);
+            PG8_LDB(B0, 0, 0); PG8_LDB(B1, 0, 1); PG8_SCHED; PG8_LDA(At, 0, 0); PG8_STAGE(PG8_SA(1, 1), a1 + hstepA, voffA);
             PG8_WAIT_V(8); PG8_WAIT_L(0); PG8_BAR; PG8_MMA(0, 0, At, B0); PG8_MMA(0, 1, At, B1); PG8_BAR; PG8_SCHED;
             PG8_LDA(At, 0, 1); PG8_STAGE(PG8_SB(0, 0), b2, voffB); PG8_STAGE(PG8_SB(0, 1), b2 + hstep, voffB); PG8_STAGE(PG8_SA(0, 0), a2, voffA);
             PG8_WAIT_V(8); PG8_WAIT_L(0); PG8_BAR; PG8_MMA(1, 0, At, B0); PG8_MMA(1, 1, At, B1); PG8_BAR; PG8_SCHED;
-            PG8_LDB(B0, 1, 0); PG8_LDB(B1, 1, 1); PG8_SCHED; PG8_LDA(At, 1, 0); PG8_STAGE(PG8_SA(0, 1), a2 + hstep, voffA);
+            PG8_LDB(B0, 1, 0); PG8_LDB(B1, 1, 1); PG8_SCHED; PG8_LDA(At, 1, 0); PG8_STAGE(PG8_SA(0, 1), a2 + hstepA, voffA);
             PG8_WAIT_V(8); PG8_WAIT_L(0); PG8_BAR; PG8_MMA(0, 0, At, B0); PG8_MMA(0, 1, At, B1); PG8_BAR; PG8_SCHED;
             PG8_LDA(At, 1, 1); PG8_STAGE(PG8_SB(1, 0), b3, voffB); PG8_STAGE(PG8_SB(1, 1), b3 + hstep, voffB); PG8_STAGE(PG8_SA(1, 0), a3, voffA);
             PG8_WAIT_V(8); PG8_WAIT_L(0); PG8_BAR; PG8_MMA(1, 0, At, B0); PG8_MMA(1, 1, At, B1); PG8_BAR; PG8_SCHED;
             } else {
-            PG8_LDB(B0, 0, 0); PG8_SCHED; PG8_LDA(At, 0, 0); PG8_STAGE(PG8_SA(1, 1), a1 + hstep, voffA);
+            PG8_LDB(B0, 0, 0); PG8_SCHED; PG8_LDA(At, 0, 0); PG8_STAGE(PG8_SA(1, 1), a1 + hstepA, voffA);
             PG8_WAIT_L(8); PG8_BAR; PG8_WAIT_L(0); PG8_MMA(0, 0, At, B0); PG8_BAR; PG8_SCHED;
             PG8_LDB(B1, 0, 1); PG8_STAGE(PG8_SB(0, 0), b2, voffB);
             PG8_BAR; PG8_WAIT_L(0); PG8_MMA(0, 1, At, B1); PG8_BAR;
@@ -113,7 +114,7 @@
             PG8_BAR; PG8_WAIT_L(0); PG8_MMA(1, 0, At, B0); PG8_BAR; PG8_SCHED;
             PG8_STAGE(PG8_SB(0, 1), b2 + hstep, voffB);
             PG8_WAIT_V(6); PG8_BAR; PG8_MMA(1, 1, At, B1); PG8_BAR;
-            PG8_LDB(B0, 1, 0); PG8_SCHED; PG8_LDA(At, 1, 0); PG8_STAGE(PG8_SA(0, 1), a2 + hstep, voffA);
+            PG8_LDB(B0, 1, 0); PG8_SCHED; PG8_LDA(At, 1, 0); PG8_STAGE(PG8_SA(0, 1), a2 + hstepA, voffA);
             PG8_WAIT_L(8); PG8_BAR; PG8_WAIT_L(0); PG8_MMA(0, 0, At, B0); PG8_BAR; PG8_SCHED;
             PG8_LDB(B1, 1, 1); PG8_STAGE(PG8_SB(1, 0), b3, voffB);
             PG8_BAR; PG8_WAIT_L(0); PG8_MMA(0, 1, At, B1); PG8_BAR;
@@ -172,15 +173,19 @@
 typedef unsigned u32x4 __attribute__((ext_vector_type(4)));
 typedef __bf16 bf16x2_t __attribute__((ext_vector_type(2)));
 
-constexpr int DM = 1024, NIN = 12288, TC = 16384, NCHUNK = 5, NSEQ = 36, NTHR = 512;
+constexpr int DM = 1024, NIN = 12288, TCMAX = 32768, NCHUNK = 3, NSEQ = 36, NTHR = 512, NPROMPT = 16384;
+__device__ __forceinline__ int chunk_row0(int c) { return c * 32768; }
+__device__ __forceinline__ int chunk_rows(int c) { return c == 2 ? 16384 : 32768; }
+__device__ __forceinline__ int seq_len_of(int g) { return g < NPROMPT ? 4096 : 2048; }
+__device__ __forceinline__ int seq_of(int g) { return g < NPROMPT ? (g >> 12) : 4 + ((g - NPROMPT) >> 11); }
 constexpr int COL_A_Q = 0, COL_A_K = 512, COL_A_V = 1024, COL_B_Q = 1536, COL_B_K = 2048, COL_B_V = 2560, COL_C_Q = 3072, COL_C_K = 4608,
               COL_C_V = 6144, COL_Z = 7680, COL_G = 9216;
 constexpr float EPS = 1e-6f, LOG2E = 1.4426950408889634f, NEGBIG = -1e30f;
 
 constexpr size_t WS_WIN = 0;
-constexpr size_t WS_WBR = WS_WIN + 2ull * NIN * DM * 2;
-constexpr size_t WS_WOUT = WS_WBR + 2ull * 3072 * 512 * 2;
-constexpr size_t WS_MOD = WS_WOUT + 2ull * DM * DM * 2;
+constexpr size_t WS_WBR = WS_WIN + (size_t)NIN * DM * 2;
+constexpr size_t WS_WOUT = WS_WBR + 3072ull * 512 * 2;
+constexpr size_t WS_MOD = WS_WOUT + (size_t)DM * DM * 2;
 constexpr size_t WS_COSA = WS_MOD + 2ull * NSEQ * 3072 * 4;
 constexpr size_t WS_SINA = WS_COSA + 4096ull * 32 * 4;
 constexpr size_t WS_COSC = WS_SINA + 4096ull * 32 * 4;
@@ -188,18 +193,15 @@
 constexpr size_t WS_LAM = WS_SINC + 4096ull * 64 * 4;
 constexpr size_t WS_GAIN = WS_LAM + 256;
 constexpr size_t WS_BAR = WS_GAIN + 2 * 6 * 128 * 4;
-constexpr size_t WS_H = WS_BAR + 16384;
-constexpr size_t WS_P = WS_H + (size_t)TC * DM * 2;
-constexpr size_t WS_T = WS_P + (size_t)TC * NIN * 2;
-constexpr size_t WS_OC = WS_T + 3ull * TC * 512 * 2;
-constexpr size_t WS_LSE = WS_OC + (size_t)TC * 1536 * 2;
-constexpr size_t WS_MT = WS_LSE + (size_t)TC * 12 * 4;
-constexpr size_t WS_MB = WS_MT + (size_t)TC * DM * 4;
-constexpr size_t WS_END = WS_MB + (size_t)TC * DM * 2;
+constexpr size_t WS_P = WS_BAR + 16384;
+constexpr size_t WS_T = WS_P + (size_t)TCMAX * NIN * 2;
+constexpr size_t WS_OC = WS_T + 3ull * TCMAX * 512 * 2;
+constexpr size_t WS_LSE = WS_OC + (size_t)TCMAX * 1536 * 2;
+constexpr size_t WS_END = WS_LSE + (size_t)TCMAX * 12 * 4;
 
 constexpr int LDS_BYTES = 159744;
 constexpr int XCH_OFF = 131072;
-constexpr int NPHASE = 1 + NCHUNK * 2 * 6;
+constexpr int NPHASE = 2 + 15 + 1 + 15;
 
 struct Params { const float* in[22]; float* out; unsigned char* ws; int ph_lo, ph_hi; };
 
@@ -269,18 +271,23 @@
     __syncthreads();
 }
 
+__device__ __forceinline__ void phase_prew(const Params& p, LAS unsigned char* lds, int l) {
+    LAS float* scr = (LAS float*)lds;
+    const int G = gridDim.x, bid = blockIdx.x;
+    constexpr int N_WIN = 16 * 192, N_WBR = 3 * 8 * 16, N_WOUT = 16 * 16, PER_L = N_WIN + N_WBR + N_WOUT;
+    for (int item = bid; item < PER_L; item += G) {
+        int it = item;
+        if (it < N_WIN) { transpose_item(p.in[7] + (size_t)l * DM * NIN, DM, NIN, (bf16_t*)(p.ws + WS_WIN), it & 15, it >> 4, true, scr); }
+        else if (it < N_WIN + N_WBR) { it -= N_WIN; const int br = it >> 7, r = it & 127;
+            transpose_item(p.in[20] + ((size_t)l * 3 + br) * 512 * 1024, 512, 1024, (bf16_t*)(p.ws + WS_WBR) + (size_t)br * 1024 * 512, r & 7, r >> 3, false, scr); }
+        else { it -= N_WIN + N_WBR; transpose_item(p.in[21] + (size_t)l * DM * DM, DM, DM, (bf16_t*)(p.ws + WS_WOUT), it & 15, it >> 4, false, scr); }
+    }
+}
+
 __device__ __forceinline__ void phase_pre(const Params& p, LAS unsigned char* lds) {
     LAS float* scr = (LAS float*)lds;
     const int G = gridDim.x, bid = blockIdx.x, t = otid();
-    constexpr int N_MOD = 96, N_WIN = 16 * 192, N_WBR = 3 * 8 * 16, N_WOUT = 16 * 16, PER_L = N_WIN + N_WBR + N_WOUT;
-    for (int item = bid; item < N_MOD + 2 * PER_L; item += G) {
-        if (item < N_MOD) { mod_item(p, item, scr); continue; }
-        int it = item - N_MOD; const int l = it / PER_L; it -= l * PER_L;
-        if (it < N_WIN) { transpose_item(p.in[7] + (size_t)l * DM * NIN, DM, NIN, (bf16_t*)(p.ws + WS_WIN) + (size_t)l * NIN * DM, it & 15, it >> 4, true, scr); }
-        else if (it < N_WIN + N_WBR) { it -= N_WIN; const int br = it >> 7, r = it & 127;
-            transpose_item(p.in[20] + ((size_t)l * 3 + br) * 512 * 1024, 512, 1024, (bf16_t*)(p.ws + WS_WBR) + ((size_t)l * 3 + br) * 1024 * 512, r & 7, r >> 3, false, scr); }
-        else { it -= N_WIN + N_WBR; transpose_item(p.in[21] + (size_t)l * DM * DM, DM, DM, (bf16_t*)(p.ws + WS_WOUT) + (size_t)l * DM * DM, it & 15, it >> 4, false, scr); }
-    }
+    for (int item = bid; item < 96; item += G) mod_item(p, item, scr);
     const int gt = bid * NTHR + t, gn = G * NTHR;
     float* cosA = (float*)(p.ws + WS_COSA); float* sinA = (float*)(p.ws + WS_SINA); float* cosC = (float*)(p.ws + WS_COSC); float* sinC = (float*)(p.ws + WS_SINC);
     for (int i = gt; i < 4096 * 96; i += gn) {
@@ -311,21 +318,25 @@
     }
 }
 
-__device__ __forceinline__ void phase_h(const float* __restrict__ xin, const float* __restrict__ lng, const float* __restrict__ mod_l, int seq0, int slog, bf16_t* H) {
+__device__ __forceinline__ void phase_h(const Params& p, int c, int l, bf16_t* H) {
     const int wave = otid() >> 6, lane = otid() & 63;
-    for (int row = blockIdx.x * 8 + wave; row < TC; row += gridDim.x * 8) {
-        const float* xr = xin + (size_t)row * DM;
+    const int row0 = chunk_row0(c), n = chunk_rows(c);
+    const float* lng = p.in[4] + l * DM;
+    const float* mod_l = (const float*)(p.ws + WS_MOD) + (size_t)l * NSEQ * 3072;
+    for (int row = blockIdx.x * 8 + wave; row < n; row += gridDim.x * 8) {
+        const int g = row0 + row;
+        const float* xr = (l == 0) ? ((g < NPROMPT) ? p.in[0] + (size_t)g * DM : p.in[1] + (size_t)(g - NPROMPT) * DM) : p.out + (size_t)g * DM;
         f32x4 v[4]; float ss = 0.f;
 #pragma unroll
         for (int j = 0; j < 4; ++j) { v[j] = *(const f32x4*)(xr + j * 256 + lane * 4); ss += v[j][0] * v[j][0] + v[j][1] * v[j][1] + v[j][2] * v[j][2] + v[j][3] * v[j][3]; }
         ss = wave_sum(ss);
         const float rstd = rsqrtf(ss * (1.f / 1024.f) + EPS);
-        const float* md = mod_l + (size_t)(seq0 + (row >> slog)) * 3072;
+        const float* md = mod_l + (size_t)seq_of(g) * 3072;
 #pragma unroll
         for (int j = 0; j < 4; ++j) {
             const int col = j * 256 + lane * 4;
-            const f32x4 g = *(const f32x4*)(lng + col), sh = *(const f32x4*)(md + col), sc = *(const f32x4*)(md + 1024 + col);
-            const f32x4 h = v[j] * rstd * g * (sc + 1.0f) + sh;
+            const f32x4 gg = *(const f32x4*)(lng + col), sh = *(const f32x4*)(md + col), sc = *(const f32x4*)(md + 1024 + col);
+            const f32x4 h = v[j] * rstd * gg * (sc + 1.0f) + sh;
             u32x2 o; o.x = pk2(h[0], h[1]); o.y = pk2(h[2], h[3]);
             *(u32x2*)(H + (size_t)row * DM + col) = o;
         }
@@ -338,7 +349,7 @@
 struct EpiIn {
     static constexpr bool PERM = true, AFTER_DRAIN = false;
     bf16_t* P; const float* cosA; const float* sinA; const float* cosC; const float* sinC;
-    const float* gtab; int smask; LAS float* xch;
+    const float* gtab; int row0; LAS float* xch;
     __device__ __forceinline__ static void piece(f32x4 a, f32x4 b, float rs, const float* glo, const float* ghi, const float* cp, const float* sp, bool rope, u32x2& pa, u32x2& pb) {
         a = a * rs * *(const f32x4*)glo; b = b * rs * *(const f32x4*)ghi;
         if (rope) { const f32x4 c = *(const f32x4*)cp, sn = *(const f32x4*)sp; const f32x4 na = a * c - b * sn, nb = b * c + a * sn; a = na; b = nb; }
@@ -361,7 +372,7 @@
                     ss += __shfl_xor(ss, 16); ss += __shfl_xor(ss, 32);
                     const float rs = rsqrtf(ss * (1.f / 64.f) + EPS) * qs;
                     const int roff = ai * 128 + m * 16;
-                    const int pos = (int)((rowg0 + roff) & (size_t)smask);
+                    const int gq = row0 + (int)rowg0 + roff; const int pos = gq & (seq_len_of(gq) - 1);
                     const float* cp = cosA + pos * 32 + 8 * fq; const float* sp = sinA + pos * 32 + 8 * fq;
                     u32x2 pa0, pb0, pa1, pb1;
                     piece(acc[ai][0][m][0], acc[ai][1][m][0], rs, g, g + 32, cp, sp, ty == 1, pa0, pb0);
@@ -394,7 +405,7 @@
                     const int roff = ai * 128 + m * 16;
                     const f32x2 t2 = *(LAS const f32x2*)(xch + (roff + rl0) * 4 + 2 * hh);
                     const float rs = rsqrtf((t2[0] + t2[1]) * (1.f / 128.f) + EPS) * qs;
-                    const int pos = (int)((rowg0 + roff) & (size_t)smask);
+                    const int gq = row0 + (int)rowg0 + roff; const int pos = gq & (seq_len_of(gq) - 1);
                     const float* cp = cosC + pos * 64 + dlo; const float* sp = sinC + pos * 64 + dlo;
                     u32x2 pa0, pb0, pa1, pb1;
                     piece(acc[ai][0][m][0], acc[ai][1][m][0], rs, g, g + 64, cp, sp, true, pa0, pb0);
@@ -427,10 +438,10 @@
 };
 
 struct BrOrder {
-    int G, c;
+    int G, c, ntile;
     __device__ __forceinline__ bool next(int i, pg8::Unit& u) const {
-        const int tk = i / 3, br = i - 3 * tk, tile = c + tk * G; if (tile >= 256) return false;
-        u.pm = (tile >> 2) + br * 64; u.pn = (tile & 3) + br * 4; return true;
+        const int tk = i / 3, br = i - 3 * tk, tile = c + tk * G; if (tile >= ntile) return false;
+        u.pm = (tile >> 2) + br * (TCMAX / 256); u.pn = (tile & 3) + br * 4; return true;
     }
     __device__ __forceinline__ void a_ready(const pg8::Unit&) const {}
     __device__ __forceinline__ void done(const pg8::Unit&) const {}
@@ -438,9 +449,9 @@
 
 struct EpiBr {
     static constexpr bool PERM = true, AFTER_DRAIN = false;
-    const bf16_t* P; float* MT; bf16_t* MB;
+    bf16_t* P;
     __device__ __forceinline__ void operator()(const f32x4 (&acc)[2][2][4][2], const pg8::Unit& u, int wr, int wc, int fr, int fq) const {
-        const int br = u.pm >> 6, pm = u.pm & 63, pn = u.pn & 3;
+        const int br = u.pm >> 7, pm = u.pm & 127, pn = u.pn & 3;
         const size_t row0 = (size_t)pm * 256 + wr * 64 + fr; const int col0 = pn * 256 + 32 * wc + 8 * fq;
 #pragma unroll
         for (int ai = 0; ai < 2; ++ai)
@@ -453,42 +464,48 @@
                     f32x4 v0 = acc[ai][bj][m][0], v1 = acc[ai][bj][m][1];
                     v0[0] *= bflo(sg.x); v0[1] *= bfhi(sg.x); v0[2] *= bflo(sg.y); v0[3] *= bfhi(sg.y);
                     v1[0] *= bflo(sg.z); v1[1] *= bfhi(sg.z); v1[2] *= bflo(sg.w); v1[3] *= bfhi(sg.w);
-                    float* mt = MT + row * DM + col;
+                    float* mt = (float*)(P + row * NIN + 1024) + col;
                     if (br > 0) { v0 += *(const f32x4*)mt; v1 += *(const f32x4*)(mt + 4); }
                     if (br < 2) { *(f32x4*)mt = v0; *(f32x4*)(mt + 4) = v1; }
-                    else *(u32x4*)(MB + row * DM + col) = pack8(v0, v1);
+                    else *(u32x4*)(P + row * NIN + col) = pack8(v0, v1);
                 }
     }
 };
 
 struct EpiOut {
     static constexpr bool PERM = true, AFTER_DRAIN = false;
-    const float* xin; float* xout; const float* mod_l; int seq0, slog;
+    const float* xp; const float* xs; float* out; const float* mod_l; int row0, layer;
     __device__ __forceinline__ void operator()(const f32x4 (&acc)[2][2][4][2], const pg8::Unit& u, int wr, int wc, int fr, int fq) const {
-        const size_t row0 = (size_t)u.pm * 256 + wr * 64 + fr; const int col0 = u.pn * 256 + 32 * wc + 8 * fq;
+        const int g0 = row0 + u.pm * 256 + wr * 64 + fr; const int col0 = u.pn * 256 + 32 * wc + 8 * fq;
 #pragma unroll
         for (int ai = 0; ai < 2; ++ai)
 #pragma unroll
             for (int m = 0; m < 4; ++m) {
-                const size_t row = row0 + ai * 128 + m * 16;
-                const float* gt = mod_l + (size_t)(seq0 + (int)(row >> slog)) * 3072 + 2048;
+                const int g = g0 + ai * 128 + m * 16;
+                const float* gt = mod_l + (size_t)seq_of(g) * 3072 + 2048;
+                const float* xr = (layer == 0) ? ((g < NPROMPT) ? xp + (size_t)g * DM : xs + (size_t)(g - NPROMPT) * DM) : out + (size_t)g * DM;
+                float* orow = out + (size_t)g * DM;
 #pragma unroll
                 for (int bj = 0; bj < 2; ++bj) {
                     const int col = col0 + bj * 128;
-                    const f32x4 g0 = *(const f32x4*)(gt + col), g1 = *(const f32x4*)(gt + col + 4);
-                    const f32x4 x0 = *(const f32x4*)(xin + row * DM + col), x1 = *(const f32x4*)(xin + row * DM + col + 4);
-                    *(f32x4*)(xout + row * DM + col) = x0 + g0 * acc[ai][bj][m][0];
-                    *(f32x4*)(xout + row * DM + col + 4) = x1 + g1 * acc[ai][bj][m][1];
+                    const f32x4 g0v = *(const f32x4*)(gt + col), g1v = *(const f32x4*)(gt + col + 4);
+                    const f32x4 x0 = *(const f32x4*)(xr + col), x1 = *(const f32x4*)(xr + col + 4);
+                    *(f32x4*)(orow + col) = x0 + g0v * acc[ai][bj][m][0];
+                    *(f32x4*)(orow + col + 4) = x1 + g1v * acc[ai][bj][m][1];
                 }
             }
     }
 };
 
-struct AttnCtx { const bf16_t* P; bf16_t* T; bf16_t* OC; float* LSE; const float* subln; const float* rpb; float lam, oml; int S, slog; };
+struct AttnCtx { const bf16_t* P; bf16_t* T; bf16_t* OC; float* LSE; const float* subln; const float* rpb; float lam, oml; int row0, n; };
 
 __device__ __forceinline__ int crow(int i, int h) { return (i & 3) + 8 * (i >> 2) + 4 * h; }
 __device__ __forceinline__ s16x4 vtr(LAS const unsigned char* p) { return __builtin_bit_cast(s16x4, __builtin_amdgcn_ds_read_tr16_b64_v4i16((LAS v4i16_t*)p)); }
 #define MFMA32(a, b, c) __builtin_amdgcn_mfma_f32_32x32x16_bf16((a), (b), (c), 0, 0, 0)
+#define DS_TR16(dst, addr, off) asm volatile("ds_read_b64_tr_b16 %0, %1 offset:%c2" : "=&v"(dst) : "v"(addr), "i"(off) : "memory")
+#define DS_RD128(dst, addr, off) asm volatile("ds_read_b128 %0, %1 offset:%c2" : "=&v"(dst) : "v"(addr), "i"(off) : "memory")
+#define LGKM0() asm volatile("s_waitcnt lgkmcnt(0)" ::: "memory")
+#define SBAR() __builtin_amdgcn_sched_barrier(0)
 
 template <int DQK, int DV, int MODE>
 __device__ __forceinline__ void attn_item(LAS unsigned char* lds, int item, const AttnCtx& cx) {
@@ -496,23 +513,22 @@
     constexpr int NQF = DQK / 16, NDV = DV / 32, NKP = DQK / 32, NVP = DV / 32, KPR = DQK / 8, VPR = DV / 8;
     static_assert(4 * HB + 4096 <= LDS_BYTES, "attention LDS");
     const int tid = otid(), lane = tid & 63, wave = __builtin_amdgcn_readfirstlane(tid >> 6), hf = wave >> 2, wq = wave & 3, r = lane & 31, h = lane >> 5, th = tid & 255;
-    const int S = cx.S, slog = cx.slog;
     const bf16_t* __restrict__ P = cx.P;
-    int head, tok0, seqbase, qcol, kcol, vcol, ntiles, qtok;
+    int head, tok0, seqbase, qcol, kcol, vcol, ntiles, qtok, S;
     int na_rows = 0, na_rs0 = 0, na_rq = 0, na_cq = 0, na_rsq = 0, na_csq = 0;
     int c_dlog = 0, c_rho = 0, c_l0 = 0, c_L = 0, c_lq = 0;
     if (MODE == 0) {
-        head = item & 3; tok0 = (item >> 2) * 128; seqbase = tok0 & ~(S - 1);
+        head = item & 3; tok0 = (item >> 2) * 128; S = seq_len_of(cx.row0 + tok0); seqbase = ((cx.row0 + tok0) & ~(S - 1)) - cx.row0;
         qcol = COL_A_Q + head * 128 + hf * 64; kcol = COL_A_K + head * 128 + hf * 64; vcol = COL_A_V + head * 128; ntiles = S >> 6;
         qtok = tok0 + 32 * wq + r;
     } else if (MODE == 1) {
-        const int unit = item * 2 + hf; head = unit & 7; tok0 = (unit >> 3) * 128; seqbase = tok0 & ~(S - 1);
+        const int unit = item * 2 + hf; head = unit & 7; tok0 = (unit >> 3) * 128; S = seq_len_of(cx.row0 + tok0); seqbase = ((cx.row0 + tok0) & ~(S - 1)) - cx.row0;
         qcol = COL_B_Q + head * 64; kcol = COL_B_K + head * 64; vcol = COL_B_V + head * 64; ntiles = 9;
         qtok = tok0 + 32 * wq + r;
         na_rows = S >> 6; const int r0 = (tok0 - seqbase) >> 6; na_rs0 = min(max(r0 - 4, 0), na_rows - 8);
         na_rq = r0 + (wq >> 1); na_cq = 32 * (wq & 1) + r; na_rsq = min(max(na_rq - 4, 0), na_rows - 8); na_csq = min(max(na_cq - 8, 0), 48);
     } else {
-        const int unit = item * 2 + hf; head = unit % 12; const int blk = unit / 12; tok0 = blk * 128; seqbase = tok0 & ~(S - 1);
+        const int unit = item * 2 + hf; head = unit % 12; const int blk = unit / 12; tok0 = blk * 128; S = seq_len_of(cx.row0 + tok0); seqbase = ((cx.row0 + tok0) & ~(S - 1)) - cx.row0;
         qcol = COL_C_Q + head * 128; kcol = COL_C_K + head * 128; vcol = COL_C_V + head * 128; ntiles = 4;
         c_dlog = 2 * (head >> 2); const int b = (tok0 - seqbase) >> 7; c_rho = b & ((1 << c_dlog) - 1); c_l0 = (b >> c_dlog) * 128; c_L = S >> c_dlog;
         c_lq = c_l0 + 32 * wq + r; qtok = seqbase + (c_lq << c_dlog) + c_rho;
@@ -554,6 +570,8 @@
 #pragma unroll
         for (int i = 0; i < 16; ++i) O[d][i] = 0.f;
     float mrun = NEGBIG, lrun = 0.f;
+#pragma unroll
+    for (int ks = 0; ks < NQF; ++ks) asm volatile("" : "+v"(qf[ks]));
     __syncthreads();
     const int q4 = (lane & 15) >> 2, p4 = lane & 3, rblk = (lane >> 4) & 1;
     for (int j = 0; j < ntiles; ++j) {
@@ -567,11 +585,21 @@
             f32x16 s0, s1;
 #pragma unroll
             for (int i = 0; i < 16; ++i) { s0[i] = 0.f; s1[i] = 0.f; }
-#pragma unroll
-            for (int ks = 0; ks < NQF; ++ks) {
-                const bf16x8 k0 = *(LAS const bf16x8*)(Kb + r * KP + (16 * ks + 8 * h) * 2);
-                const bf16x8 k1 = *(LAS const bf16x8*)(Kb + (32 + r) * KP + (16 * ks + 8 * h) * 2);
-                s0 = MFMA32(k0, qf[ks], s0); s1 = MFMA32(k1, qf[ks], s1);
+            const unsigned kaddr = (unsigned)(size_t)Kb + r * KP + 16 * h;
+            const unsigned vaddr = (unsigned)(size_t)Vb + (4 * h + q4) * VP + (16 * rblk + 4 * p4) * 2;
+            bf16x8 kfr[2][4];
+#define K_ISSUE(b, kb) do { DS_RD128(kfr[b][0], kaddr, (2 * (kb)) * 32); DS_RD128(kfr[b][1], kaddr, 32 * KP + (2 * (kb)) * 32); \
+                            DS_RD128(kfr[b][2], kaddr, (2 * (kb) + 1) * 32); DS_RD128(kfr[b][3], kaddr, 32 * KP + (2 * (kb) + 1) * 32); } while (0)
+            s16x4 vlo[2][4], vhi[2][4];
+#define V_ISSUE(b, d) do { _Pragma("unroll") for (int k4 = 0; k4 < 4; ++k4) { DS_TR16(vlo[b][k4], vaddr, (16 * k4) * VP + (d) * 64); DS_TR16(vhi[b][k4], vaddr, (16 * k4 + 8) * VP + (d) * 64); } } while (0)
+            K_ISSUE(0, 0);
+#pragma unroll
+            for (int kb = 0; kb < NQF / 2; ++kb) {
+                LGKM0(); SBAR();
+                s0 = MFMA32(kfr[kb & 1][0], qf[2 * kb], s0); s1 = MFMA32(kfr[kb & 1][1], qf[2 * kb], s1);
+                s0 = MFMA32(kfr[kb & 1][2], qf[2 * kb + 1], s0); s1 = MFMA32(kfr[kb & 1][3], qf[2 * kb + 1], s1);
+                SBAR();
+                if (kb + 1 < NQF / 2) K_ISSUE((kb + 1) & 1, kb + 1); else V_ISSUE(0, 0);
             }
             if (MODE == 1) {
                 const int rk = na_rs0 + j; const int bbase = (rk - na_rq + 7) * 31 + 15 - na_cq;
@@ -595,35 +623,39 @@
             float mx = fmaxf(s0[0], s1[0]);
 #pragma unroll
             for (int i = 1; i < 16; ++i) mx = fmaxf(mx, fmaxf(s0[i], s1[i]));
-            mx = fmaxf(mx, __shfl_xor(mx, 32));
+            { auto rr = __builtin_amdgcn_permlane32_swap(__float_as_uint(mx), __float_as_uint(mx), false, false); mx = fmaxf(__uint_as_float(rr[0]), __uint_as_float(rr[1])); }
             const float mn = fmaxf(mrun, mx), alpha = fast_exp2(mrun - mn);
+            const bool moved = __builtin_amdgcn_ballot_w64(mn > mrun) != 0ull;
             mrun = mn;
             float ps = 0.f;
 #pragma unroll
             for (int i = 0; i < 16; ++i) { s0[i] = fast_exp2(s0[i] - mn); s1[i] = fast_exp2(s1[i] - mn); ps += s0[i] + s1[i]; }
             lrun = lrun * alpha + ps;
-#pragma unroll
-            for (int d = 0; d < NDV; ++d)
-#pragma unroll
-                for (int i = 0; i < 16; ++i) O[d][i] *= alpha;
+            if (moved) {
+#pragma unroll
+                for (int d = 0; d < NDV; ++d)
+#pragma unroll
+                    for (int i = 0; i < 16; ++i) O[d][i] *= alpha;
+            }
             bf16x8 pa[2][2];
             { u32x4 w;
               w.x = pk2(s0[0], s0[1]); w.y = pk2(s0[2], s0[3]); w.z = pk2(s0[4], s0[5]); w.w = pk2(s0[6], s0[7]); pa[0][0] = __builtin_bit_cast(bf16x8, w);
               w.x = pk2(s0[8], s0[9]); w.y = pk2(s0[10], s0[11]); w.z = pk2(s0[12], s0[13]); w.w = pk2(s0[14], s0[15]); pa[0][1] = __builtin_bit_cast(bf16x8, w);
               w.x = pk2(s1[0], s1[1]); w.y = pk2(s1[2], s1[3]); w.z = pk2(s1[4], s1[5]); w.w = pk2(s1[6], s1[7]); pa[1][0] = __builtin_bit_cast(bf16x8, w);
               w.x = pk2(s1[8], s1[9]); w.y = pk2(s1[10], s1[11]); w.z = pk2(s1[12], s1[13]); w.w = pk2(s1[14], s1[15]); pa[1][1] = __builtin_bit_cast(bf16x8, w); }
-            LAS const unsigned char* vl = Vb + (4 * h + q4) * VP + (16 * rblk + 4 * p4) * 2;
-#pragma unroll
-            for (int d = 0; d < NDV; ++d)
-#pragma unroll
-                for (int t = 0; t < 2; ++t)
-#pragma unroll
-                    for (int sp = 0; sp < 2; ++sp) {
-                        const s16x4 lo = vtr(vl + (32 * t + 16 * sp) * VP + d * 64);
-                        const s16x4 hi = vtr(vl + (32 * t + 16 * sp + 8) * VP + d * 64);
-                        const bf16x8 vf = __builtin_shufflevector(lo, hi, 0, 1, 2, 3, 4, 5, 6, 7);
-                        O[d] = MFMA32(vf, pa[t][sp], O[d]);
-                    }
+#pragma unroll
+            for (int d = 0; d < NDV; ++d) {
+                LGKM0(); SBAR();
+#pragma unroll
+                for (int k4 = 0; k4 < 4; ++k4) {
+                    const bf16x8 vf = __builtin_shufflevector(vlo[d & 1][k4], vhi[d & 1][k4], 0, 1, 2, 3, 4, 5, 6, 7);
+                    O[d] = MFMA32(vf, pa[k4 >> 1][k4 & 1], O[d]);
+                }
+                SBAR();
+                if (d + 1 < NDV) V_ISSUE((d + 1) & 1, d + 1);
+            }
+#undef K_ISSUE
+#undef V_ISSUE
         }
         if (j + 1 < ntiles) lstore((j + 1) & 1);
         __syncthreads();
@@ -678,7 +710,7 @@
                 u32x2 o;
                 o.x = pk2(O[d][4 * g4] * inv * bflo(sz.x), O[d][4 * g4 + 1] * inv * bfhi(sz.x));
                 o.y = pk2(O[d][4 * g4 + 2] * inv * bflo(sz.y), O[d][4 * g4 + 3] * inv * bfhi(sz.y));
-                *(u32x2*)(cx.T + (size_t)TC * 512 + (size_t)qtok * 512 + head * 64 + dv) = o;
+                *(u32x2*)(cx.T + (size_t)TCMAX * 512 + (size_t)qtok * 512 + head * 64 + dv) = o;
             }
     } else {
 #pragma unroll
@@ -693,19 +725,16 @@
     }
 }
 
-constexpr int N_ITEM_A = (TC / 128) * 4, N_ITEM_B = (TC / 128) * 8 / 2, N_ITEM_C = (TC / 128) * 12 / 2;
 __device__ __forceinline__ void phase_attn(LAS unsigned char* lds, const AttnCtx& cx) {
-    const int G = gridDim.x, c = blockIdx.x;
-    for (int rep = 0; rep < (DUP_PH == 20 ? 2 : 1); ++rep)
-    if (PH_MASK & 8) for (int it = c; it < N_ITEM_A; it += G) attn_item<64, 128, 0>(lds, it, cx);
-    for (int rep = 0; rep < (DUP_PH == 21 ? 2 : 1); ++rep)
-    if (PH_MASK & 16) for (int it = c; it < N_ITEM_C; it += G) attn_item<128, 128, 2>(lds, it, cx);
-    for (int rep = 0; rep < (DUP_PH == 22 ? 2 : 1); ++rep)
-    if (PH_MASK & 32) for (int it = c; it < N_ITEM_B; it += G) attn_item<64, 64, 1>(lds, it, cx);
-}
-
-__device__ __forceinline__ void phase_cmix(const bf16_t* __restrict__ P, const bf16_t* __restrict__ OC, const float* __restrict__ LSE, bf16_t* T2) {
-    for (int idx = blockIdx.x * NTHR + otid(); idx < TC * 64; idx += gridDim.x * NTHR) {
+    const int G = gridDim.x, c = blockIdx.x, nb = cx.n >> 7;
+    for (int it = c; it < nb * 4; it += G) attn_item<64, 128, 0>(lds, it, cx);
+    for (int it = c; it < nb * 6; it += G) attn_item<128, 128, 2>(lds, it, cx);
+    for (int it = c; it < nb * 4; it += G) attn_item<64, 64, 1>(lds, it, cx);
+}
+
+__device__ __forceinline__ void phase_cmix(const bf16_t* __restrict__ P, const bf16_t* __restrict__ OC, const float* __restrict__ LSE, bf16_t* T2, int n) {
+#pragma unroll 4
+    for (int idx = blockIdx.x * NTHR + otid(); idx < n * 64; idx += gridDim.x * NTHR) {
         const int tok = idx >> 6, c8 = idx & 63, hh = c8 >> 4, dv = (c8 & 15) * 8;
         const float l0 = LSE[(size_t)tok * 12 + hh], l1 = LSE[(size_t)tok * 12 + 4 + hh], l2 = LSE[(size_t)tok * 12 + 8 + hh];
         const float mx = fmaxf(l0, fmaxf(l1, l2));
@@ -803,42 +832,38 @@
     __syncthreads();
     XcdBarrier bar; bar.bar = (unsigned*)(ws + WS_BAR); bar.x = 0; bar.st = bst;
     if (p.ph_hi - p.ph_lo > 1) bar = xcd_barrier_post((unsigned*)(ws + WS_BAR), bst);
+    bf16_t* P = (bf16_t*)(ws + WS_P); bf16_t* T = (bf16_t*)(ws + WS_T); bf16_t* H = T; bf16_t* OC = (bf16_t*)(ws + WS_OC); float* LSE = (float*)(ws + WS_LSE);
     for (int ph = p.ph_lo; ph < p.ph_hi; ++ph) {
         if (ph > p.ph_lo) { if (ph == 1) cg::this_grid().sync(); else xcd_barrier(bar); }
-        if (ph == 0) { for (int rep = 0; rep < (DUP_PH == 30 ? 2 : 1); ++rep) { if (PH_MASK & 1) phase_pre(p, lds); } continue; }
-        const int q = ph - 1, cl = q / 6, k = q - cl * 6, c = cl >> 1, l = cl & 1;
-        const int S = (c == 0) ? 4096 : 2048, slog = (c == 0) ? 12 : 11, seq0 = (c == 0) ? 0 : 4 + (c - 1) * 8;
-        const float* xin = (l == 0) ? ((c == 0) ? p.in[0] : p.in[1] + (size_t)(c - 1) * TC * DM) : p.out + (size_t)c * TC * DM;
-        float* xout = p.out + (size_t)c * TC * DM;
+        if (ph == 0) { phase_pre(p, lds); phase_prew(p, lds, 0); continue; }
+        if (ph == 1) { phase_h(p, 0, 0, H); continue; }
+        if (ph == 17) { phase_prew(p, lds, 1); phase_h(p, 0, 1, H); continue; }
+        const int l = (ph > 17) ? 1 : 0, q = ph - (l ? 18 : 2), c = q / 5, k = q - c * 5;
+        const int row0 = chunk_row0(c), n = chunk_rows(c);
         const float* mod_l = (const float*)(ws + WS_MOD) + (size_t)l * NSEQ * 3072;
-        bf16_t* H = (bf16_t*)(ws + WS_H); bf16_t* P = (bf16_t*)(ws + WS_P); bf16_t* T = (bf16_t*)(ws + WS_T); bf16_t* OC = (bf16_t*)(ws + WS_OC);
-        float* LSE = (float*)(ws + WS_LSE); float* MT = (float*)(ws + WS_MT); bf16_t* MB = (bf16_t*)(ws + WS_MB);
-        const int nrep = (k == DUP_PH && (k != 5 || l == 0)) ? 2 : 1;
-        for (int rep = 0; rep < nrep; ++rep)
         if (k == 0) {
-            if (PH_MASK & 2) phase_h(xin, p.in[4] + l * DM, mod_l, seq0, slog, H);
+            pg8::Gemm g{H, (const bf16_t*)(ws + WS_WIN), n, NIN, DM, DM};
+            pg8::StaticOrder So; So.init(n, NIN, (int)gridDim.x, (int)blockIdx.x);
+            EpiIn E{P, (const float*)(ws + WS_COSA), (const float*)(ws + WS_SINA), (const float*)(ws + WS_COSC), (const float*)(ws + WS_SINC),
+                    (const float*)(ws + WS_GAIN) + l * 6 * 128, row0, (LAS float*)(lds + XCH_OFF)};
+            pg8::gemm_phase<EpiIn, pg8::StaticOrder, true, true>(lds, g, So, E);
         } else if (k == 1) {
-            pg8::Gemm g{H, (const bf16_t*)(ws + WS_WIN) + (size_t)l * NIN * DM, TC, NIN, DM};
-            pg8::StaticOrder So; So.init(TC, NIN, (int)gridDim.x, (int)blockIdx.x);
-            EpiIn E{P, (const float*)(ws + WS_COSA), (const float*)(ws + WS_SINA), (const float*)(ws + WS_COSC), (const float*)(ws + WS_SINC),
-                    (const float*)(ws + WS_GAIN) + l * 6 * 128, S - 1, (LAS float*)(lds + XCH_OFF)};
-            if (PH_MASK & 4) pg8::gemm_phase<EpiIn, pg8::StaticOrder, true, true>(lds, g, So, E);
+            const float* L = (const float*)(ws + WS_LAM);
+            AttnCtx cx{P, T, OC, LSE, p.in[14] + l * 128, p.in[17] + (size_t)l * 8 * 465, L[l], L[2 + l], row0, n};
+            phase_attn(lds, cx);
         } else if (k == 2) {
-            const float* L = (const float*)(ws + WS_LAM);
-            AttnCtx cx{P, T, OC, LSE, p.in[14] + l * 128, p.in[17] + (size_t)l * 8 * 465, L[l], L[2 + l], S, slog};
-            phase_attn(lds, cx);
+            phase_cmix(P, OC, LSE, T + (size_t)2 * TCMAX * 512, n);
         } else if (k == 3) {
-            if (PH_MASK & 64) phase_cmix(P, OC, LSE, T + (size_t)2 * TC * 512);
-        } else if (k == 4) {
-            pg8::Gemm g{T, (const bf16_t*)(ws + WS_WBR) + (size_t)l * 3072 * 512, 3 * TC, 3072, 512};
-            BrOrder So{(int)gridDim.x, (int)blockIdx.x};
-            EpiBr E{P, MT, MB};
-            if (PH_MASK & 128) pg8::gemm_phase<EpiBr, BrOrder, true, true>(lds, g, So, E);
+            pg8::Gemm g{T, (const bf16_t*)(ws + WS_WBR), 3 * TCMAX, 3072, 512, 512};
+            BrOrder So{(int)gridDim.x, (int)blockIdx.x, (n >> 8) * 4};
+            EpiBr E{P};
+            pg8::gemm_phase<EpiBr, BrOrder, true, true>(lds, g, So, E);
         } else {
-            pg8::Gemm g{MB, (const bf16_t*)(ws + WS_WOUT) + (size_t)l * DM * DM, TC, DM, DM};
-            pg8::StaticOrder So; So.init(TC, DM, (int)gridDim.x, (int)blockIdx.x);
-            EpiOut E{xin, xout, mod_l, seq0, slog};
-            if (PH_MASK & 256) pg8::gemm_phase<EpiOut, pg8::StaticOrder, true, true>(lds, g, So, E);
+            pg8::Gemm g{P, (const bf16_t*)(ws + WS_WOUT), n, DM, DM, NIN};
+            pg8::StaticOrder So; So.init(n, DM, (int)gridDim.x, (int)blockIdx.x);
+            EpiOut E{p.in[0], p.in[1], p.out, mod_l, row0, l};
+            pg8::gemm_phase<EpiOut, pg8::StaticOrder, true, true>(lds, g, So, E);
+            if (c < 2) phase_h(p, c + 1, l, H);
         }
     }
 }
```
